# Optimization experiments

Hardware: AMD Instinct MI355X
Metric: run time of the kernel (lower is better)

The kernel has to match this reference:

```python
"""Hybrid diffusion / flow-matching backbone: DEPTH layers of one trunk.

Each layer has two adaLN-modulated pre-RMSNorm sub-layers.
  1. A parallel-branch token mixer. One combined input projection feeds three branches:
     (A) bidirectional gated linear attention (GLA, chunked, low-rank data-dependent decay);
     (B) grouped-query softmax attention with per-head RMS-normalised q/k and 2-D axial rotary
         positions on latent tokens, swept in 128-query blocks;
     (C) centred width-4 depthwise conv followed by a bidirectional RG-LRU.
     Each branch is projected to D_MODEL, the branches are merged with per-channel sigmoid gates
     computed from the normalised input, and one output projection follows.
  2. A dense SwiGLU FFN.
The context sequence is an un-noised prefix that uses the same weights. It is modulated by
SiLU(c_ctx) instead of SiLU(c) and reads only context tokens. Latent tokens read all latent
and all context tokens: the context K/V are appended in the softmax, and the GLA / RG-LRU
latent scans start from the final context state of their own direction.

Inputs:  x (BATCH, SEQ, D_MODEL), c (BATCH, D_MODEL), ctx (BATCH, CTX_LEN, D_MODEL), c_ctx (D_MODEL,),
         per-layer weights stacked along a leading DEPTH axis.
Output:  latent stream (BATCH, SEQ, D_MODEL) after the final RMSNorm.
"""
import jax
import jax.numpy as jnp
from jax import lax
import numpy as np

D_MODEL = 2048
BATCH = 4
SEQ = 2048
DEPTH = 4

GRID_W = 64
CTX_LEN = 256
NORM_EPS = 1e-6
N_MOD = 6

GLA_HEADS = 4
GLA_DK = D_MODEL // 2
GLA_DV = D_MODEL
GLA_HDK = GLA_DK // GLA_HEADS
GLA_HDV = GLA_DV // GLA_HEADS
GLA_RANK = 16
GLA_GATE_NORM = 16.0
GLA_CHUNK = 64

ATT_HEADS = 16
ATT_KV_HEADS = 4
ATT_HD = 128
ATT_GROUP = ATT_HEADS // ATT_KV_HEADS
ATT_Q = ATT_HEADS * ATT_HD
ATT_KV = ATT_KV_HEADS * ATT_HD
Q_BLOCK = 128
ROPE_THETA = 10000.0
ROPE_AXIS_PAIRS = ATT_HD // 4

LRU_W = D_MODEL
LRU_BLOCKS = 16
LRU_BS = LRU_W // LRU_BLOCKS
LRU_C = 8.0
CONV_W = 4
CONV_LEFT = 2

N_BRANCH = 3
FFN_HIDDEN = -(-8 * D_MODEL // (3 * 256)) * 256

SPLITS = (GLA_DK, GLA_DK, GLA_DV, GLA_DV, 2 * GLA_RANK, ATT_Q, ATT_KV, ATT_KV, LRU_W, LRU_W, N_BRANCH * D_MODEL)
N_IN = sum(SPLITS)


def rmsnorm(x, g):
    xf = x.astype(jnp.float32)
    y = xf * lax.rsqrt(jnp.mean(xf * xf, axis=-1, keepdims=True) + NORM_EPS)
    return (y * g.astype(jnp.float32)).astype(x.dtype)


def modulate(x, shift, scale):
    return x * (1 + scale) + shift


def split_cols(p):
    return jnp.split(p, np.cumsum(SPLITS)[:-1].tolist(), axis=-1)


def flip(z):
    return jnp.flip(z, axis=1)


def axial_rope(n_tokens):
    '''cos/sin tables (T, ATT_HD/2): first half of the rotary pairs encode the row, second half the column.'''
    rows = n_tokens // GRID_W
    row = jnp.repeat(jnp.arange(rows, dtype=jnp.float32), GRID_W)
    col = jnp.tile(jnp.arange(GRID_W, dtype=jnp.float32), rows)
    inv = ROPE_THETA ** (-jnp.arange(ROPE_AXIS_PAIRS, dtype=jnp.float32) / ROPE_AXIS_PAIRS)
    ang = jnp.concatenate([row[:, None] * inv, col[:, None] * inv], axis=-1)
    return jnp.cos(ang), jnp.sin(ang)


def apply_rope(x, cos, sin):
    c_ = cos[None, :, None, :].astype(x.dtype)
    s_ = sin[None, :, None, :].astype(x.dtype)
    x1, x2 = x[..., 0::2], x[..., 1::2]
    return jnp.stack([x1 * c_ - x2 * s_, x1 * s_ + x2 * c_], axis=-1).reshape(x.shape)


def gla_scan(q, k, v, log_a, s0):
    '''One directional chunked GLA pass.
    q, k, log_a: (B, T, H, DK); v: (B, T, H, DV); s0: (B, H, DK, DV) float32.
    S_t = diag(a_t) S_{t-1} + k_t^T v_t ; o_t = q_t S_t.  Returns (o (B,T,H,DV), S_T).'''
    B, T, H, _ = q.shape
    n = T // GLA_CHUNK

    def chunks(z):
        return z.astype(jnp.float32).reshape(B, n, GLA_CHUNK, H, z.shape[-1]).transpose(1, 0, 3, 2, 4)

    qc, kc, vc, gc = chunks(q), chunks(k), chunks(v), chunks(log_a)
    b = jnp.cumsum(gc, axis=3)
    b_last = b[:, :, :, -1:, :]
    q_dec = qc * jnp.exp(b)
    k_dec = kc * jnp.exp(b_last - b)
    lower = jnp.tril(jnp.ones((GLA_CHUNK, GLA_CHUNK), dtype=bool))
    att = jnp.einsum('nbhid,nbhjd->nbhij', q_dec, kc * jnp.exp(-b))
    att = jnp.where(lower, att, 0.0)
    o_intra = jnp.einsum('nbhij,nbhjv->nbhiv', att, vc)

    def step(s, xs):
        qd, kd, vv, dl = xs
        o = jnp.einsum('bhid,bhdv->bhiv', qd, s)
        s = s * dl[:, :, 0, :, None] + jnp.einsum('bhjd,bhjv->bhdv', kd, vv)
        return s, o

    s_fin, o_inter = lax.scan(step, s0, (q_dec, k_dec, vc, jnp.exp(b_last)))
    o = (o_intra + o_inter).transpose(1, 0, 3, 2, 4).reshape(B, T, H, v.shape[-1])
    return o.astype(v.dtype), s_fin


def gla_prep(q, k, v, dec, w_decay, b_decay):
    B, T, _ = q.shape
    la = jax.nn.log_sigmoid(
        jnp.einsum('btnr,nrk->btnk', dec.reshape(B, T, 2, GLA_RANK).astype(jnp.float32), w_decay.astype(jnp.float32))
        + b_decay.astype(jnp.float32)) / GLA_GATE_NORM
    la = la.reshape(B, T, 2, GLA_HEADS, GLA_HDK)
    qh = q.reshape(B, T, GLA_HEADS, GLA_HDK) * (GLA_HDK ** -0.5)
    kh = k.reshape(B, T, GLA_HEADS, GLA_HDK)
    vh = v.reshape(B, T, GLA_HEADS, GLA_HDV)
    return qh, kh, vh, la[:, :, 0], la[:, :, 1]


def gla_out(o, r, norm_g):
    B, T = o.shape[:2]
    return rmsnorm(o, norm_g).reshape(B, T, GLA_DV).astype(r.dtype) * jax.nn.silu(r)


def gla_branch(q, k, v, r, dec, cq, ck, cv, cr, cdec, w_decay, b_decay, norm_g, need_ctx):
    qh, kh, vh, lf, lb = gla_prep(q, k, v, dec, w_decay, b_decay)
    cqh, ckh, cvh, clf, clb = gla_prep(cq, ck, cv, cdec, w_decay, b_decay)
    B = q.shape[0]
    s0 = jnp.zeros((B, GLA_HEADS, GLA_HDK, GLA_HDV), jnp.float32)
    oc_f, s_f = gla_scan(cqh, ckh, cvh, clf, s0)
    oc_b, s_b = gla_scan(flip(cqh), flip(ckh), flip(cvh), flip(clb), s0)
    o_f, _ = gla_scan(qh, kh, vh, lf, s_f)
    o_b, _ = gla_scan(flip(qh), flip(kh), flip(vh), flip(lb), s_b)
    out = gla_out(o_f + flip(o_b), r, norm_g)
    out_c = gla_out(oc_f + flip(oc_b), cr, norm_g) if need_ctx else None
    return out, out_c


def gqa_attend(q, k, v):
    s = jnp.einsum('bqkgd,bskd->bkgqs', q.astype(jnp.float32), k.astype(jnp.float32)) * (ATT_HD ** -0.5)
    p = jax.nn.softmax(s, axis=-1)
    return jnp.einsum('bkgqs,bskd->bqkgd', p.astype(v.dtype), v)


def gqa_branch(q, k, v, cq, ck, cv, q_g, k_g, cos, sin, need_ctx):
    B, T, _ = q.shape
    Lc = cq.shape[1]

    def heads(z, n):
        return z.reshape(z.shape[0], z.shape[1], n, ATT_HD)

    qh = apply_rope(rmsnorm(heads(q, ATT_HEADS), q_g), cos, sin)
    kh = apply_rope(rmsnorm(heads(k, ATT_KV_HEADS), k_g), cos, sin)
    vh = heads(v, ATT_KV_HEADS)
    cqh = rmsnorm(heads(cq, ATT_HEADS), q_g)
    ckh = rmsnorm(heads(ck, ATT_KV_HEADS), k_g)
    cvh = heads(cv, ATT_KV_HEADS)
    k_all = jnp.concatenate([kh, ckh], axis=1)
    v_all = jnp.concatenate([vh, cvh], axis=1)
    nb = T // Q_BLOCK
    qb = qh.reshape(B, nb, Q_BLOCK, ATT_KV_HEADS, ATT_GROUP, ATT_HD).transpose(1, 0, 2, 3, 4, 5)
    o = lax.map(lambda blk: gqa_attend(blk, k_all, v_all), qb)
    out = o.transpose(1, 0, 2, 3, 4, 5).reshape(B, T, ATT_Q)
    out_c = None
    if need_ctx:
        out_c = gqa_attend(cqh.reshape(B, Lc, ATT_KV_HEADS, ATT_GROUP, ATT_HD), ckh, cvh).reshape(B, Lc, ATT_Q)
    return out, out_c


def dwconv_centred(x, w, b):
    T = x.shape[1]
    xp = jnp.pad(x, ((0, 0), (CONV_LEFT, CONV_W - 1 - CONV_LEFT), (0, 0)))
    out = b
    for j in range(CONV_W):
        out = out + xp[:, j:j + T] * w[j]
    return out


def _lin_combine(left, right):
    a_l, b_l = left
    a_r, b_r = right
    return a_l * a_r, a_r * b_l + b_r


def rglru_scan(x, w_a, b_a, w_i, b_i, lam, h0, reset_first):
    '''h_t = a_t h_{t-1} + sqrt(1 - a_t^2) (i_t x_t), a_t = sigmoid(lam)^(8 r_t). x (B,T,W), h0 (B,W).'''
    B, T, W = x.shape
    xf = x.astype(jnp.float32)
    xb = xf.reshape(B, T, LRU_BLOCKS, LRU_BS)
    r = jax.nn.sigmoid(jnp.einsum('btnk,nkj->btnj', xb, w_a.astype(jnp.float32)).reshape(B, T, W) + b_a)
    i = jax.nn.sigmoid(jnp.einsum('btnk,nkj->btnj', xb, w_i.astype(jnp.float32)).reshape(B, T, W) + b_i)
    log_a = -LRU_C * r * jax.nn.softplus(-lam.astype(jnp.float32))
    a = jnp.exp(log_a)
    mult = jnp.sqrt(-jnp.expm1(2.0 * log_a))
    if reset_first:
        mult = mult.at[:, 0].set(1.0)
    a_cum, h = lax.associative_scan(_lin_combine, (a, mult * i * xf), axis=1)
    h = h + a_cum * h0[:, None]
    return h.astype(x.dtype), h[:, -1]


def lru_branch(x_lat, y_lat, x_ctx, y_ctx, conv_w, conv_b, w_a, b_a, w_i, b_i, lam, need_ctx):
    xl = dwconv_centred(x_lat, conv_w, conv_b)
    xc = dwconv_centred(x_ctx, conv_w, conv_b)
    h0 = jnp.zeros((x_lat.shape[0], LRU_W), jnp.float32)
    hc_f, s_f = rglru_scan(xc, w_a[0], b_a[0], w_i[0], b_i[0], lam[0], h0, True)
    hc_b, s_b = rglru_scan(flip(xc), w_a[1], b_a[1], w_i[1], b_i[1], lam[1], h0, True)
    hl_f, _ = rglru_scan(xl, w_a[0], b_a[0], w_i[0], b_i[0], lam[0], s_f, False)
    hl_b, _ = rglru_scan(flip(xl), w_a[1], b_a[1], w_i[1], b_i[1], lam[1], s_b, False)
    out = (hl_f + flip(hl_b)) * jax.nn.gelu(y_lat)
    out_c = (hc_f + flip(hc_b)) * jax.nn.gelu(y_ctx) if need_ctx else None
    return out, out_c


def merge_project(o_a, o_b, o_c, gate_logits, b_merge, w_branch, w_out):
    B, T, _ = o_a.shape
    gates = jax.nn.sigmoid(gate_logits.reshape(B, T, N_BRANCH, D_MODEL).astype(jnp.float32) + b_merge)
    proj = jnp.einsum('btnw,nwd->btnd', jnp.stack([o_a, o_b, o_c], axis=2), w_branch)
    merged = jnp.einsum('btnd,btnd->btd', gates.astype(proj.dtype), proj)
    return merged @ w_out


def hybrid_mixer(u, uc, w_in, gla_w_decay, gla_b_decay, gla_norm_g, q_norm_g, k_norm_g,
                 conv_w, conv_b, lru_w_a, lru_b_a, lru_w_i, lru_b_i, lru_lambda,
                 b_merge, w_branch, w_out, cos, sin, need_ctx):
    g_q, g_k, g_v, g_r, g_dec, a_q, a_k, a_v, l_x, l_y, gates = split_cols(u @ w_in)
    cg_q, cg_k, cg_v, cg_r, cg_dec, ca_q, ca_k, ca_v, cl_x, cl_y, cgates = split_cols(uc @ w_in)
    o_gla, oc_gla = gla_branch(g_q, g_k, g_v, g_r, g_dec, cg_q, cg_k, cg_v, cg_r, cg_dec,
                               gla_w_decay, gla_b_decay, gla_norm_g, need_ctx)
    o_att, oc_att = gqa_branch(a_q, a_k, a_v, ca_q, ca_k, ca_v, q_norm_g, k_norm_g, cos, sin, need_ctx)
    o_lru, oc_lru = lru_branch(l_x, l_y, cl_x, cl_y, conv_w, conv_b, lru_w_a, lru_b_a,
                               lru_w_i, lru_b_i, lru_lambda, need_ctx)
    y = merge_project(o_gla, o_att, o_lru, gates, b_merge, w_branch, w_out)
    yc = merge_project(oc_gla, oc_att, oc_lru, cgates, b_merge, w_branch, w_out) if need_ctx else None
    return y, yc


def swiglu(u, w_in, w_out):
    g, up = jnp.split(u @ w_in, 2, axis=-1)
    return (jax.nn.silu(g) * up) @ w_out


def setup_inputs(seed: int = 0) -> dict:
    key = jax.random.key(seed)
    ks = iter(jax.random.split(key, 32))
    f32 = jnp.float32
    D = D_MODEL

    def nrm(shape, scale):
        return jax.random.normal(next(ks), shape, f32) * scale

    u = jax.random.uniform(next(ks), (DEPTH, 2, LRU_W), f32, 0.9, 0.999)
    p = u ** (1.0 / LRU_C)
    return {
        'x': nrm((BATCH, SEQ, D), 1.0),
        'c': nrm((BATCH, D), 1.0),
        'ctx': nrm((BATCH, CTX_LEN, D), 1.0),
        'c_ctx': nrm((D,), 1.0),
        'w_mod': nrm((DEPTH, D, N_MOD * D), 0.5 * D ** -0.5),
        'b_mod': nrm((DEPTH, N_MOD * D), 0.02),
        'norm_mix_g': 1.0 + nrm((DEPTH, D), 0.02),
        'norm_ffn_g': 1.0 + nrm((DEPTH, D), 0.02),
        'w_in': nrm((DEPTH, D, N_IN), D ** -0.5),
        'gla_w_decay': nrm((DEPTH, 2, GLA_RANK, GLA_DK), GLA_RANK ** -0.5),
        'gla_b_decay': nrm((DEPTH, 2, GLA_DK), 0.5),
        'gla_norm_g': 1.0 + nrm((DEPTH, GLA_HDV), 0.02),
        'q_norm_g': 1.0 + nrm((DEPTH, ATT_HD), 0.02),
        'k_norm_g': 1.0 + nrm((DEPTH, ATT_HD), 0.02),
        'conv_w': nrm((DEPTH, CONV_W, LRU_W), CONV_W ** -0.5),
        'conv_b': nrm((DEPTH, LRU_W), 0.02),
        'lru_w_a': nrm((DEPTH, 2, LRU_BLOCKS, LRU_BS, LRU_BS), LRU_BS ** -0.5),
        'lru_b_a': nrm((DEPTH, 2, LRU_W), 0.02),
        'lru_w_i': nrm((DEPTH, 2, LRU_BLOCKS, LRU_BS, LRU_BS), LRU_BS ** -0.5),
        'lru_b_i': nrm((DEPTH, 2, LRU_W), 0.02),
        'lru_lambda': jnp.log(p) - jnp.log1p(-p),
        'b_merge': nrm((DEPTH, N_BRANCH, D), 0.02),
        'w_branch': nrm((DEPTH, N_BRANCH, GLA_DV, D), GLA_DV ** -0.5),
        'w_out': nrm((DEPTH, D, D), D ** -0.5),
        'w_ffn_in': nrm((DEPTH, D, 2 * FFN_HIDDEN), D ** -0.5),
        'w_ffn_out': nrm((DEPTH, FFN_HIDDEN, D), FFN_HIDDEN ** -0.5),
        'final_norm_g': 1.0 + nrm((D,), 0.02),
    }


def reference(x, c, ctx, c_ctx, w_mod, b_mod, norm_mix_g, norm_ffn_g, w_in, gla_w_decay, gla_b_decay,
              gla_norm_g, q_norm_g, k_norm_g, conv_w, conv_b, lru_w_a, lru_b_a, lru_w_i, lru_b_i,
              lru_lambda, b_merge, w_branch, w_out, w_ffn_in, w_ffn_out, final_norm_g):
    T = x.shape[1]
    cos, sin = axial_rope(T)
    sc = jax.nn.silu(c)
    scc = jax.nn.silu(c_ctx)
    h, hc = x, ctx
    for l in range(DEPTH):
        need_ctx = l < DEPTH - 1
        m = sc @ w_mod[l] + b_mod[l]
        mc = scc @ w_mod[l] + b_mod[l]
        sh1, s1, g1, sh2, s2, g2 = [z[:, None] for z in jnp.split(m, N_MOD, axis=-1)]
        csh1, cs1, cg1, csh2, cs2, cg2 = jnp.split(mc, N_MOD, axis=-1)
        u = modulate(rmsnorm(h, norm_mix_g[l]), sh1, s1)
        uc = modulate(rmsnorm(hc, norm_mix_g[l]), csh1, cs1)
        y, yc = hybrid_mixer(u, uc, w_in[l], gla_w_decay[l], gla_b_decay[l], gla_norm_g[l],
                             q_norm_g[l], k_norm_g[l], conv_w[l], conv_b[l], lru_w_a[l], lru_b_a[l],
                             lru_w_i[l], lru_b_i[l], lru_lambda[l], b_merge[l], w_branch[l], w_out[l],
                             cos, sin, need_ctx)
        h = h + g1 * y
        h = h + g2 * swiglu(modulate(rmsnorm(h, norm_ffn_g[l]), sh2, s2), w_ffn_in[l], w_ffn_out[l])
        if need_ctx:
            hc = hc + cg1 * yc
            hc = hc + cg2 * swiglu(modulate(rmsnorm(hc, norm_ffn_g[l]), csh2, cs2), w_ffn_in[l], w_ffn_out[l])
    return rmsnorm(h, final_norm_g)
```

## Files before the change

### kernel.hip

```cpp
#include <hip/hip_runtime.h>
#include <hip/hip_bf16.h>
#include <cstdio>
#include <cstdint>
#define LAS __attribute__((address_space(3)))
#define GAS __attribute__((address_space(1)))
namespace pg8 {
#define PG8_LAS __attribute__((address_space(3)))
typedef unsigned short bf16_t;
typedef short bf16x8 __attribute__((ext_vector_type(8)));
typedef float f32x4 __attribute__((ext_vector_type(4)));
typedef unsigned u32x4 __attribute__((ext_vector_type(4)));
constexpr int BM = 256, BK = 64, HALF = 128, HTB = HALF * BK * 2  , STAGE_BYTES = 8 * HTB, NXCD = 8, WGM = 8;

__host__ __device__ __forceinline__ int lds_byte(int r, int c) { const int st = (r >> 4) * 2 + (c >> 5), rr = r & 15, cc = c & 31, ob = rr * 64 + cc * 2; return st * 1024 + (ob ^ (((ob >> 9) & 1) << 5)); }
__host__ __device__ __forceinline__ void stage_rc(int b, int& R, int& C) { const int st = b / 1024, sb = b % 1024, swz = sb ^ (((sb >> 9) & 1) << 5); R = (st >> 1) * 16 + swz / 64; C = (st & 1) * 32 + (swz % 64) / 2; }
__host__ __device__ __forceinline__ int perm32(int rho) { const int n = rho >> 4, i = rho & 15; return 8 * (i >> 2) + 4 * n + (i & 3); }

struct Unit { int pm, pn; };
struct Gemm { const bf16_t* A; const bf16_t* Bt; int M, N, K; };

struct StaticOrder {
    int nM, nN, nwg, G, c;
    __host__ __device__ void init(int M, int N, int G_, int c_) { nM = M / BM; nN = N / BM; nwg = nM * nN; G = G_; c = c_; }
    __host__ __device__ bool next(int i, Unit& u) const {
        const long L = (long)i * G + c; if (L >= nwg) return false;
        int wgid = (int)L; { const int q = nwg / NXCD, r = nwg % NXCD, xcd = wgid % NXCD, off = wgid / NXCD; wgid = (xcd < r ? xcd * (q + 1) : r * (q + 1) + (xcd - r) * q) + off; }
        const int nig = WGM * nN, gid = wgid / nig, fm = gid * WGM, gsz = (nM - fm) < WGM ? (nM - fm) : WGM;
        u.pm = fm + ((wgid % nig) % gsz); u.pn = (wgid % nig) / gsz; return true;
    }
    __device__ __forceinline__ void a_ready(const Unit&) const {}
    __device__ __forceinline__ void done(const Unit&) const {}
};

__device__ __forceinline__ unsigned cvt_pk_bf16(float lo, float hi) { unsigned r; asm volatile("v_cvt_pk_bf16_f32 %0, %1, %2" : "=v"(r) : "v"(lo), "v"(hi)); return r; }
template <class Epi, class Sched, bool ALIGN_EPI = false, bool SP2 = false>
__device__ __forceinline__ void gemm_phase(PG8_LAS unsigned char* lds, const Gemm g, const Sched& S, const Epi& E) {
    int tid_ = threadIdx.x; asm volatile("" : "+v"(tid_));
    const int tid = tid_, wid = __builtin_amdgcn_readfirstlane(tid >> 6), lane = tid & 63, wr = wid >> 2, wc = wid & 3, fr = lane & 15, fq = lane >> 4;
    const int K = g.K, nt = K / BK;
    unsigned voffA[2], voffB[2];
#pragma unroll
    for (int i = 0; i < 2; ++i) { int R, C; stage_rc(tid * 16 + i * 8192, R, C); const int Rb = Epi::PERM ? ((R & ~31) + perm32(R & 31)) : R;
        voffA[i] = (unsigned)(R * K + C) * 2u; voffB[i] = (unsigned)(Rb * K + C) * 2u; }
    const size_t kstep = (size_t)(BK * 2);
    const size_t hstep = (size_t)HALF * K * 2;
    const size_t tstep = 2 * hstep;
    const unsigned ldsw = (unsigned)wid * 1024u;
    const int aoff = lds_byte(wr * 64 + fr, fq * 8), boff = lds_byte(wc * 32 + fr, fq * 8);
#define PG8_SA(b, h) (((b) * 2 + (h)) * HTB)
#define PG8_SB(b, h) ((4 + (b) * 2 + (h)) * HTB)
#define PG8_STAGE(bufoff, gbase, voff) do { _Pragma("unroll") for (int _i = 0; _i < 2; ++_i) \
        __builtin_amdgcn_global_load_lds((const unsigned*)((const char*)(gbase) + (voff)[_i]), (PG8_LAS unsigned*)(lds + (bufoff) + ldsw + _i * 8192), 16, 0, 0); } while (0)
#define PG8_LDA(dst, b, h) do { _Pragma("unroll") for (int m = 0; m < 4; ++m) _Pragma("unroll") for (int k = 0; k < 2; ++k) dst[m][k] = *(const PG8_LAS bf16x8*)(lds + PG8_SA(b, h) + aoff + m * 2048 + k * 1024); } while (0)
#define PG8_LDB(dst, b, h) do { _Pragma("unroll") for (int n = 0; n < 2; ++n) _Pragma("unroll") for (int k = 0; k < 2; ++k) dst[n][k] = *(const PG8_LAS bf16x8*)(lds + PG8_SB(b, h) + boff + n * 2048 + k * 1024); } while (0)
#define PG8_MMA(ai, bj, At, Bt) do { __builtin_amdgcn_s_setprio(1); _Pragma("unroll") for (int m = 0; m < 4; ++m) _Pragma("unroll") for (int n = 0; n < 2; ++n) _Pragma("unroll") for (int k = 0; k < 2; ++k) \
        acc[ai][bj][m][n] = __builtin_amdgcn_mfma_f32_16x16x32_bf16(Bt[n][k], At[m][k], acc[ai][bj][m][n], 0, 0, 0); __builtin_amdgcn_s_setprio(0); } while (0)
#define PG8_WAIT_V(n) asm volatile("s_waitcnt vmcnt(" #n ")" ::: "memory")
#define PG8_WAIT_L(n) asm volatile("s_waitcnt lgkmcnt(" #n ")" ::: "memory")
#define PG8_BAR __builtin_amdgcn_s_barrier()
#define PG8_SCHED __builtin_amdgcn_sched_barrier(0)
    Unit cur, nxt; int ui = 0;
    if (!S.next(0, cur)) return;
    f32x4 acc[2][2][4][2];
#pragma unroll
    for (int a = 0; a < 2; ++a)
#pragma unroll
        for (int b = 0; b < 2; ++b)
#pragma unroll
            for (int m = 0; m < 4; ++m)
#pragma unroll
                for (int n = 0; n < 2; ++n) acc[a][b][m][n] = (f32x4){0.f, 0.f, 0.f, 0.f};
    bf16x8 At[4][2], B0[2][2], B1[2][2];
    const char* cA = (const char*)g.A + (size_t)cur.pm * tstep; const char* cB = (const char*)g.Bt + (size_t)cur.pn * tstep;
    S.a_ready(cur);
    if constexpr (SP2) {
        PG8_STAGE(PG8_SB(0, 0), cB, voffB); PG8_STAGE(PG8_SB(0, 1), cB + hstep, voffB); PG8_STAGE(PG8_SA(0, 0), cA, voffA); PG8_STAGE(PG8_SA(0, 1), cA + hstep, voffA);
        if (wr == 1) PG8_BAR;
        PG8_WAIT_V(2); PG8_BAR;
        PG8_STAGE(PG8_SB(1, 0), cB + kstep, voffB); PG8_STAGE(PG8_SA(1, 0), cA + kstep, voffA); PG8_STAGE(PG8_SB(1, 1), cB + hstep + kstep, voffB);
        PG8_WAIT_V(6); PG8_BAR;
    } else {
        PG8_STAGE(PG8_SB(0, 0), cB, voffB); PG8_STAGE(PG8_SA(0, 0), cA, voffA); PG8_STAGE(PG8_SB(0, 1), cB + hstep, voffB); PG8_STAGE(PG8_SA(0, 1), cA + hstep, voffA);
        if (wr == 1) PG8_BAR;
        PG8_WAIT_V(4); PG8_BAR;
        PG8_STAGE(PG8_SB(1, 0), cB + kstep, voffB); PG8_STAGE(PG8_SA(1, 0), cA + kstep, voffA); PG8_STAGE(PG8_SB(1, 1), cB + hstep + kstep, voffB);
        PG8_WAIT_V(6); PG8_BAR;
    }
    for (;;) {
        const bool has_next = S.next(ui + 1, nxt);
        const char* nA = has_next ? (const char*)g.A + (size_t)nxt.pm * tstep : cA; const char* nB = has_next ? (const char*)g.Bt + (size_t)nxt.pn * tstep : cB;
        for (int t = 0; t < nt; t += 2) {
            const bool last = (t == nt - 2);
            const char* a1 = cA + (size_t)(t + 1) * kstep;
            const char* a2 = last ? nA : cA + (size_t)(t + 2) * kstep; const char* b2 = last ? nB : cB + (size_t)(t + 2) * kstep;
            const char* a3 = a2 + kstep; const char* b3 = b2 + kstep;
            if (last && has_next) S.a_ready(nxt);
            if constexpr (SP2) {
            PG8_LDB(B0, 0, 0); PG8_LDB(B1, 0, 1); PG8_SCHED; PG8_LDA(At, 0, 0); PG8_STAGE(PG8_SA(1, 1), a1 + hstep, voffA);
            PG8_WAIT_V(8); PG8_WAIT_L(0); PG8_BAR; PG8_MMA(0, 0, At, B0); PG8_MMA(0, 1, At, B1); PG8_BAR; PG8_SCHED;
            PG8_LDA(At, 0, 1); PG8_STAGE(PG8_SB(0, 0), b2, voffB); PG8_STAGE(PG8_SB(0, 1), b2 + hstep, voffB); PG8_STAGE(PG8_SA(0, 0), a2, voffA);
            PG8_WAIT_V(8); PG8_WAIT_L(0); PG8_BAR; PG8_MMA(1, 0, At, B0); PG8_MMA(1, 1, At, B1); PG8_BAR; PG8_SCHED;
            PG8_LDB(B0, 1, 0); PG8_LDB(B1, 1, 1); PG8_SCHED; PG8_LDA(At, 1, 0); PG8_STAGE(PG8_SA(0, 1), a2 + hstep, voffA);
            PG8_WAIT_V(8); PG8_WAIT_L(0); PG8_BAR; PG8_MMA(0, 0, At, B0); PG8_MMA(0, 1, At, B1); PG8_BAR; PG8_SCHED;
            PG8_LDA(At, 1, 1); PG8_STAGE(PG8_SB(1, 0), b3, voffB); PG8_STAGE(PG8_SB(1, 1), b3 + hstep, voffB); PG8_STAGE(PG8_SA(1, 0), a3, voffA);
            PG8_WAIT_V(8); PG8_WAIT_L(0); PG8_BAR; PG8_MMA(1, 0, At, B0); PG8_MMA(1, 1, At, B1); PG8_BAR; PG8_SCHED;
            } else {
            PG8_LDB(B0, 0, 0); PG8_SCHED; PG8_LDA(At, 0, 0); PG8_STAGE(PG8_SA(1, 1), a1 + hstep, voffA);
            PG8_WAIT_L(8); PG8_BAR; PG8_WAIT_L(0); PG8_MMA(0, 0, At, B0); PG8_BAR; PG8_SCHED;
            PG8_LDB(B1, 0, 1); PG8_STAGE(PG8_SB(0, 0), b2, voffB);
            PG8_BAR; PG8_WAIT_L(0); PG8_MMA(0, 1, At, B1); PG8_BAR;
            PG8_LDA(At, 0, 1); PG8_STAGE(PG8_SA(0, 0), a2, voffA);
            PG8_BAR; PG8_WAIT_L(0); PG8_MMA(1, 0, At, B0); PG8_BAR; PG8_SCHED;
            PG8_STAGE(PG8_SB(0, 1), b2 + hstep, voffB);
            PG8_WAIT_V(6); PG8_BAR; PG8_MMA(1, 1, At, B1); PG8_BAR;
            PG8_LDB(B0, 1, 0); PG8_SCHED; PG8_LDA(At, 1, 0); PG8_STAGE(PG8_SA(0, 1), a2 + hstep, voffA);
            PG8_WAIT_L(8); PG8_BAR; PG8_WAIT_L(0); PG8_MMA(0, 0, At, B0); PG8_BAR; PG8_SCHED;
            PG8_LDB(B1, 1, 1); PG8_STAGE(PG8_SB(1, 0), b3, voffB);
            PG8_BAR; PG8_WAIT_L(0); PG8_MMA(0, 1, At, B1); PG8_BAR;
            PG8_LDA(At, 1, 1); PG8_STAGE(PG8_SA(1, 0), a3, voffA);
            PG8_BAR; PG8_WAIT_L(0); PG8_MMA(1, 0, At, B0); PG8_BAR; PG8_SCHED;
            PG8_STAGE(PG8_SB(1, 1), b3 + hstep, voffB);
            PG8_WAIT_V(6); PG8_BAR; PG8_MMA(1, 1, At, B1); PG8_BAR;
            }
        }
        if constexpr (ALIGN_EPI) { if (wr == 0) PG8_BAR; }
        if constexpr (!Epi::AFTER_DRAIN) { E(acc, cur, wr, wc, fr, fq); S.done(cur); }
        if (!has_next) break;
#pragma unroll
        for (int a = 0; a < 2; ++a)
#pragma unroll
            for (int b = 0; b < 2; ++b)
#pragma unroll
                for (int m = 0; m < 4; ++m)
#pragma unroll
                    for (int n = 0; n < 2; ++n) acc[a][b][m][n] = (f32x4){0.f, 0.f, 0.f, 0.f};
        cur = nxt; cA = nA; cB = nB; ++ui;
        if constexpr (ALIGN_EPI) { if (wr == 1) PG8_BAR; }
    }
    PG8_WAIT_V(0);
    if constexpr (!ALIGN_EPI) { if (wr == 0) PG8_BAR; }
    PG8_BAR;
    if constexpr (Epi::AFTER_DRAIN) { E.fused(acc, cur, wr, wc, fr, fq, lds, wid, lane); S.done(cur); }
#undef PG8_SA
#undef PG8_SB
#undef PG8_STAGE
#undef PG8_LDA
#undef PG8_LDB
#undef PG8_MMA
#undef PG8_WAIT_V
#undef PG8_WAIT_L
#undef PG8_BAR
#undef PG8_SCHED
}
}
#define XB_TMO      128
#define XB_XCNT(j)  (256  + 64 * (j))
#define XB_XSUB(j)  (1280 + 64 * (j))
#define XB_XGEN(j)  (2304 + 64 * (j))
#define XB_TOP      3328
#define XB_TOPGEN   3392
#define XCD_BAR_WORDS 3456
#define XB_SPIN_CAP (1u << 18)

__device__ __forceinline__ unsigned xb_ld(unsigned* p)              { return __hip_atomic_load(p, __ATOMIC_RELAXED, __HIP_MEMORY_SCOPE_AGENT); }
__device__ __forceinline__ unsigned xb_add(unsigned* p, unsigned v) { return __hip_atomic_fetch_add(p, v, __ATOMIC_RELAXED, __HIP_MEMORY_SCOPE_AGENT); }
__device__ __forceinline__ unsigned xb_xcc_id() { return (unsigned)__builtin_amdgcn_s_getreg((3 << 11) | 20) & 0xFu; }
#define XB_SPIN(cond, bar) do { unsigned _sp = 0; while (cond) { __builtin_amdgcn_s_sleep(1); \
    if ((++_sp & 255u) == 0u) { if (xb_ld(&(bar)[XB_TMO])) break; if (_sp > XB_SPIN_CAP) { atomicAdd(&(bar)[XB_TMO], 1u); break; } } } } while (0)

struct XcdBarrier {
    unsigned* bar; unsigned x;
    volatile LAS unsigned* st;
};

__device__ __forceinline__ XcdBarrier xcd_barrier_post(unsigned* bar, volatile LAS unsigned* st) {
    XcdBarrier b; b.bar = bar; b.x = xb_xcc_id(); b.st = st;
    if (threadIdx.x == 0) (void)xb_add(&bar[XB_XCNT(b.x)], 1u);
    return b;
}
__device__ __forceinline__ void xcd_barrier_complete(unsigned* bar, unsigned x, unsigned& nloc, unsigned& nx) {
    const unsigned G = gridDim.x * gridDim.y * gridDim.z;
    unsigned sum, cnt, mine, sp = 0u;
    for (;;) {
        sum = 0u; cnt = 0u; mine = 0u;
#pragma unroll
        for (unsigned j = 0; j < 16; ++j) { const unsigned c = xb_ld(&bar[XB_XCNT(j)]); sum += c; cnt += (c > 0u) ? 1u : 0u; mine = (j == x) ? c : mine; }
        if (sum == G) break;
        __builtin_amdgcn_s_sleep(1);
        if ((++sp & 255u) == 0u) { if (xb_ld(&bar[XB_TMO])) break; if (sp > XB_SPIN_CAP) { atomicAdd(&bar[XB_TMO], 1u); break; } }
    }
    nloc = mine > 0u ? mine : 1u; nx = cnt > 0u ? cnt : 1u;
}

__device__ __forceinline__ void xcd_barrier(const XcdBarrier& b) {
    asm volatile("s_waitcnt vmcnt(0)" ::: "memory");
    __syncthreads();
    if (threadIdx.x == 0) {
        unsigned* bar = b.bar;
        __builtin_amdgcn_s_waitcnt(0);
        unsigned nloc = b.st[0], nx = b.st[1];
        if (nloc == 0u) { xcd_barrier_complete(bar, b.x, nloc, nx); b.st[0] = nloc; b.st[1] = nx; }
        const unsigned old = xb_add(&bar[XB_XSUB(b.x)], 1u);
        const unsigned gen = old / nloc;
        if (old + 1u == (gen + 1u) * nloc) {
            __builtin_amdgcn_fence(__ATOMIC_RELEASE, "agent");
            asm volatile("s_waitcnt vmcnt(0)" ::: "memory");
            const unsigned og = xb_add(&bar[XB_TOP], 1u);
            const unsigned tg = og / nx;
            if (og + 1u == (tg + 1u) * nx) xb_add(&bar[XB_TOPGEN], 1u);
            else XB_SPIN(xb_ld(&bar[XB_TOPGEN]) == tg, bar);
            __builtin_amdgcn_fence(__ATOMIC_ACQUIRE, "agent");
            xb_add(&bar[XB_XGEN(b.x)], 1u);
            asm volatile("s_waitcnt vmcnt(0)" ::: "memory");
        } else {
            XB_SPIN(xb_ld(&bar[XB_XGEN(b.x)]) == gen, bar);
            __builtin_amdgcn_fence(__ATOMIC_ACQUIRE, "agent");
            asm volatile("s_waitcnt vmcnt(0)" ::: "memory");
        }
    }
    __syncthreads();
}
#ifndef PH_MASK
#define PH_MASK 0xFFFFFFFFu
#endif
#define EN(k) (((PH_MASK) >> (k)) & 1u)
namespace mk {
typedef unsigned short bf16;
typedef short bf16x8 __attribute__((ext_vector_type(8)));
typedef short s16x4 __attribute__((ext_vector_type(4)));
typedef float f32x2 __attribute__((ext_vector_type(2)));
typedef float f32x4 __attribute__((ext_vector_type(4)));
typedef float f32x16 __attribute__((ext_vector_type(16)));
typedef unsigned u32x2 __attribute__((ext_vector_type(2)));
typedef unsigned u32x4 __attribute__((ext_vector_type(4)));

constexpr int D = 2048, NB = 4, TL = 2048, LC = 256, TT = 2304, M = NB * TT, DEPTH = 4;
constexpr int NIN = 19488, NP = 19456, NINP = 19712, FF = 5632, NF1 = 11264;
constexpr int C_GQ = 0, C_GK = 1024, C_GV = 2048, C_GR = 4096, C_AQ = 6144, C_AK = 8192, C_AV = 8704, C_LX = 9216, C_LY = 11264, C_GATE = 13312;
constexpr float EPS = 1e-6f;
constexpr int NWAVES = 8, NTHR = 512;

enum { I_X = 0, I_C, I_CTX, I_CCTX, I_WMOD, I_BMOD, I_NMIX, I_NFFN, I_WIN, I_GWD, I_GBD, I_GNG, I_QNG, I_KNG, I_CW, I_CB, I_LWA, I_LBA, I_LWI, I_LBI, I_LAM, I_BMERGE, I_WBR, I_WOUT,
       I_WF1, I_WF2, I_FNG, N_INPUTS };

constexpr size_t MiB = 1u << 20;
constexpr size_t WS_CTL = 0, CTL_ZERO_BYTES = 1 * MiB;
constexpr size_t WS_MOD = 1 * MiB, WS_ROPE = 2 * MiB, WS_DEC = 4 * MiB, WS_DL = 6 * MiB, WS_WL = 8 * MiB;
constexpr size_t WS_WIN = 16 * MiB, WIN_L = 77 * MiB;
constexpr size_t WS_WBR = 324 * MiB, WBR_L = 24 * MiB;
constexpr size_t WS_WOUT = 420 * MiB, WOUT_L = 8 * MiB;
constexpr size_t WS_WF1 = 452 * MiB, WF1_L = 44 * MiB;
constexpr size_t WS_WF2 = 628 * MiB, WF2_L = 22 * MiB;
constexpr size_t WS_H = 716 * MiB, WS_U = 788 * MiB, WS_PROJ = 824 * MiB;
constexpr size_t WS_QD = 1166 * MiB, QD_ONE = 18 * MiB;
constexpr size_t WS_OF = 1274 * MiB, WS_OB = 1310 * MiB;
constexpr size_t WS_LA = 1346 * MiB, ACT36 = 36 * MiB;
constexpr size_t WS_HS = 1490 * MiB;
constexpr size_t WS_OBR = 1562 * MiB;
constexpr size_t WS_MF = 1670 * MiB, WS_MG = 1742 * MiB, WS_ACT = 1778 * MiB, WS_END = 1877 * MiB;
static_assert((size_t)NINP * D * 2 == WIN_L && (size_t)M * NP * 2 == 342 * MiB && (size_t)M * D * 4 == 72 * MiB && (size_t)M * FF * 2 == 99 * MiB, "ws map");
constexpr int CW_BAR = 4096;

constexpr int LDS_MAIN = 155648, MISC_OFF = LDS_MAIN, LDS_BYTES = LDS_MAIN + 256;

__device__ __forceinline__ float bf2f(unsigned v) { return __uint_as_float(v << 16); }
__device__ __forceinline__ float bflo(unsigned v) { return __uint_as_float(v << 16); }
__device__ __forceinline__ float bfhi(unsigned v) { return __uint_as_float(v & 0xffff0000u); }
typedef __bf16 bf16x2_t __attribute__((ext_vector_type(2)));
__device__ __forceinline__ unsigned pk2(float lo, float hi) { f32x2 v = {lo, hi}; bf16x2_t b = __builtin_convertvector(v, bf16x2_t); return __builtin_bit_cast(unsigned, b); }
__device__ __forceinline__ bf16 f2bf(float f) { return (bf16)(pk2(f, 0.f) & 0xffffu); }
__device__ __forceinline__ float wave_sum(float v) {
#pragma unroll
    for (int o = 1; o < 64; o <<= 1) v += __shfl_xor(v, o);
    return v;
}
__device__ __forceinline__ float sigmoidf_(float x) { return 1.0f / (1.0f + __expf(-x)); }
__device__ __forceinline__ float siluf_(float x) { return x / (1.0f + __expf(-x)); }
__device__ __forceinline__ float gelu_tanh(float x) { const float u = 1.5957691216f * (x + 0.044715f * x * x * x); return x / (1.0f + __expf(-u)); }
__device__ __forceinline__ int crow(int r, int hi) { return (r & 3) + 8 * (r >> 2) + 4 * hi; }
#define MFMA32(a, b, c) __builtin_amdgcn_mfma_f32_32x32x16_bf16((a), (b), (c), 0, 0, 0)
#define MFMA16(a, b, c) __builtin_amdgcn_mfma_f32_16x16x32_bf16((a), (b), (c), 0, 0, 0)
typedef short v4i16_t __attribute__((ext_vector_type(4)));
__device__ __forceinline__ s16x4 vtr(LAS unsigned char* p) { return __builtin_bit_cast(s16x4, __builtin_amdgcn_ds_read_tr16_b64_v4i16((LAS v4i16_t*)p)); }
__device__ __forceinline__ bf16x8 cat8(s16x4 lo, s16x4 hi) { return __builtin_shufflevector(lo, hi, 0, 1, 2, 3, 4, 5, 6, 7); }

struct KArgs { const float* in[N_INPUTS]; float* out; unsigned char* ws; int ph_lo, ph_hi; };
struct Frame {
    LAS unsigned char* lds;
    int tid, lane, wave, vcu, G;
    const KArgs* ka;
    unsigned char* ws;
};
__device__ __forceinline__ void refresh(Frame& F) { int t = threadIdx.x; asm volatile("" : "+v"(t)); F.tid = t; F.lane = t & 63; F.wave = __builtin_amdgcn_readfirstlane(t >> 6); }
}

namespace pg8 {
__device__ __forceinline__ float ep_sigmoid(float x) { return 1.0f / (1.0f + __expf(-x)); }
struct EpiProj {
    static constexpr bool PERM = true, AFTER_DRAIN = false;
    bf16_t* P; float* DEC;
    __device__ __forceinline__ void operator()(const f32x4 (&acc)[2][2][4][2], const Unit& u, int wr, int wc, int fr, int fq) const {
        const int row0 = u.pm * BM + wr * 64 + fr;
        if (u.pn < 76) {
            const int col0 = u.pn * BM + wc * 32 + 8 * fq;
#pragma unroll
            for (int ai = 0; ai < 2; ++ai)
#pragma unroll
                for (int m = 0; m < 4; ++m) { bf16_t* rowp = P + (size_t)(row0 + ai * HALF + m * 16) * mk::NP + col0;
#pragma unroll
                    for (int bj = 0; bj < 2; ++bj) { const f32x4 v0 = acc[ai][bj][m][0], v1 = acc[ai][bj][m][1];
                        u32x4 w; w.x = cvt_pk_bf16(v0[0], v0[1]); w.y = cvt_pk_bf16(v0[2], v0[3]); w.z = cvt_pk_bf16(v1[0], v1[1]); w.w = cvt_pk_bf16(v1[2], v1[3]);
                        *(u32x4*)(rowp + bj * HALF) = w; } }
        } else if (wc == 0) {
#pragma unroll
            for (int ai = 0; ai < 2; ++ai)
#pragma unroll
                for (int m = 0; m < 4; ++m) { float* rp = DEC + (size_t)(row0 + ai * HALF + m * 16) * 32 + 8 * fq;
                    *(f32x4*)rp = acc[ai][0][m][0]; *(f32x4*)(rp + 4) = acc[ai][0][m][1]; }
        }
    }
};
struct EpiBranch {
    static constexpr bool PERM = true, AFTER_DRAIN = false;
    const bf16_t* P; const float* bmerge; float* MF; bf16_t* MG;
    __device__ __forceinline__ void operator()(const f32x4 (&acc)[2][2][4][2], const Unit& u, int wr, int wc, int fr, int fq) const {
        const int n = u.pn >> 3, pn = u.pn & 7, pm = u.pm - 36 * n;
        const int row0 = pm * BM + wr * 64 + fr, col0 = pn * BM + wc * 32 + 8 * fq;
        f32x4 bm[2][2];
#pragma unroll
        for (int bj = 0; bj < 2; ++bj)
#pragma unroll
            for (int q = 0; q < 2; ++q) bm[bj][q] = *(const f32x4*)(bmerge + n * 2048 + col0 + bj * HALF + 4 * q);
#pragma unroll
        for (int ai = 0; ai < 2; ++ai)
#pragma unroll
            for (int m = 0; m < 4; ++m) { const size_t row = (size_t)(row0 + ai * HALF + m * 16);
#pragma unroll
                for (int bj = 0; bj < 2; ++bj) { const int col = col0 + bj * HALF;
                    const u32x4 gl = *(const u32x4*)(P + row * mk::NP + mk::C_GATE + n * 2048 + col);
                    f32x4 g0, g1;
                    g0[0] = __uint_as_float(gl.x << 16); g0[1] = __uint_as_float(gl.x & 0xffff0000u); g0[2] = __uint_as_float(gl.y << 16); g0[3] = __uint_as_float(gl.y & 0xffff0000u);
                    g1[0] = __uint_as_float(gl.z << 16); g1[1] = __uint_as_float(gl.z & 0xffff0000u); g1[2] = __uint_as_float(gl.w << 16); g1[3] = __uint_as_float(gl.w & 0xffff0000u);
                    f32x4 v0, v1;
#pragma unroll
                    for (int e = 0; e < 4; ++e) { v0[e] = acc[ai][bj][m][0][e] * ep_sigmoid(g0[e] + bm[bj][0][e]); v1[e] = acc[ai][bj][m][1][e] * ep_sigmoid(g1[e] + bm[bj][1][e]); }
                    float* mf = MF + row * 2048 + col;
                    if (n == 0) { *(f32x4*)mf = v0; *(f32x4*)(mf + 4) = v1; }
                    else if (n == 1) { *(f32x4*)mf = *(const f32x4*)mf + v0; *(f32x4*)(mf + 4) = *(const f32x4*)(mf + 4) + v1; }
                    else { v0 = *(const f32x4*)mf + v0; v1 = *(const f32x4*)(mf + 4) + v1;
                        u32x4 w; w.x = cvt_pk_bf16(v0[0], v0[1]); w.y = cvt_pk_bf16(v0[2], v0[3]); w.z = cvt_pk_bf16(v1[0], v1[1]); w.w = cvt_pk_bf16(v1[2], v1[3]);
                        *(u32x4*)(MG + row * 2048 + col) = w; } } }
    }
};
struct EpiRes {
    static constexpr bool PERM = false, AFTER_DRAIN = false;
    float* H; const float* gate;
    __device__ __forceinline__ void operator()(const f32x4 (&acc)[2][2][4][2], const Unit& u, int wr, int wc, int fr, int fq) const {
        const int b = u.pm / 9, rt = (u.pm - 9 * b) < 8 ? b : 4;
        const int row0 = u.pm * BM + wr * 64 + fr, col0 = u.pn * BM + wc * 32 + 4 * fq;
        f32x4 gv[2][2];
#pragma unroll
        for (int bj = 0; bj < 2; ++bj)
#pragma unroll
            for (int n = 0; n < 2; ++n) gv[bj][n] = *(const f32x4*)(gate + rt * 12288 + col0 + bj * HALF + n * 16);
#pragma unroll
        for (int ai = 0; ai < 2; ++ai)
#pragma unroll
            for (int m = 0; m < 4; ++m) { float* hp = H + (size_t)(row0 + ai * HALF + m * 16) * 2048 + col0;
#pragma unroll
                for (int bj = 0; bj < 2; ++bj)
#pragma unroll
                    for (int n = 0; n < 2; ++n) { float* p = hp + bj * HALF + n * 16; *(f32x4*)p = *(const f32x4*)p + gv[bj][n] * acc[ai][bj][m][n]; } }
    }
};
struct EpiSwiglu {
    static constexpr bool PERM = true, AFTER_DRAIN = false;
    bf16_t* ACT;
    __device__ __forceinline__ void operator()(const f32x4 (&acc)[2][2][4][2], const Unit& u, int wr, int wc, int fr, int fq) const {
        const int row0 = u.pm * BM + wr * 64 + fr, col0 = u.pn * HALF + wc * 32 + 8 * fq;
#pragma unroll
        for (int ai = 0; ai < 2; ++ai)
#pragma unroll
            for (int m = 0; m < 4; ++m) { float v[8];
#pragma unroll
                for (int n = 0; n < 2; ++n)
#pragma unroll
                    for (int e = 0; e < 4; ++e) { const float g = acc[ai][0][m][n][e], up = acc[ai][1][m][n][e]; v[4 * n + e] = g / (1.0f + __expf(-g)) * up; }
                u32x4 w; w.x = cvt_pk_bf16(v[0], v[1]); w.y = cvt_pk_bf16(v[2], v[3]); w.z = cvt_pk_bf16(v[4], v[5]); w.w = cvt_pk_bf16(v[6], v[7]);
                *(u32x4*)(ACT + (size_t)(row0 + ai * HALF + m * 16) * mk::FF + col0) = w; }
    }
};
struct BranchOrder {
    StaticOrder so;
    __device__ void init(int G, int c) { so.init(mk::M, 2048, G, c); }
    __device__ bool next(int i, Unit& u) const { const int it = i / 3, n = i - 3 * it; if (!so.next(it, u)) return false; u.pm += 36 * n; u.pn += 8 * n; return true; }
    __device__ __forceinline__ void a_ready(const Unit&) const {}
    __device__ __forceinline__ void done(const Unit&) const {}
};
}

namespace att {
using namespace mk;
constexpr int DH = 128, NW = 8, QBLK = 32, KVBLK = 64;
constexpr float SCALE = 0.088388347648318440f;
constexpr float THR = 8.f;
constexpr int LDQ = NP, LDK = NP, LDO = D;
constexpr int SHM_V = KVBLK * DH * 2, SHM_K = KVBLK * DH * 2, SHM_ATTN = 2 * SHM_V + 2 * SHM_K + NW * 64 * 4;
#define KSWZ(row, colB) ((row) * 256 + ((colB) ^ (((row) & 7) << 4)))
#define SBAR() __builtin_amdgcn_sched_barrier(0)
__device__ __forceinline__ unsigned cvtpk(float lo, float hi) { unsigned r; asm volatile("v_cvt_pk_bf16_f32 %0, %1, %2" : "=v"(r) : "v"(lo), "v"(hi)); return r; }
__device__ __forceinline__ void partialSM(f32x16& p0, f32x16& p1, float& m_reg, float& mn, float& alpha) {
  constexpr float C = SCALE * 1.4426950408889634f;
  float pmax = p0[0];
#pragma unroll
  for (int r = 1; r < 16; ++r) pmax = fmaxf(pmax, p0[r]);
#pragma unroll
  for (int r = 0; r < 16; ++r) pmax = fmaxf(pmax, p1[r]);
  { auto rr = __builtin_amdgcn_permlane32_swap(__float_as_uint(pmax), __float_as_uint(pmax), false, false);
    pmax = fmaxf(__uint_as_float(rr[0]), __uint_as_float(rr[1])); }
  if (__builtin_expect(__all(pmax - m_reg <= THR / SCALE), 1)) { mn = m_reg; alpha = 1.f; }
  else { mn = fmaxf(m_reg, pmax); alpha = __builtin_amdgcn_exp2f((m_reg - mn) * C); m_reg = mn; }
  float mnC = -mn * C;
#pragma unroll
  for (int r = 0; r < 16; ++r) p0[r] = fmaf(p0[r], C, mnC);
#pragma unroll
  for (int r = 0; r < 16; ++r) p1[r] = fmaf(p1[r], C, mnC);
#pragma unroll
  for (int r = 0; r < 16; ++r) p0[r] = __builtin_amdgcn_exp2f(p0[r]);
}
__device__ __forceinline__ void finishSM(f32x16& p0, f32x16& p1, float alpha, float& l_reg, bf16x8& pa0, bf16x8& pa1, bf16x8& pa2, bf16x8& pa3) {
#pragma unroll
  for (int r = 0; r < 16; ++r) p1[r] = __builtin_amdgcn_exp2f(p1[r]);
  float ps = 0;
#pragma unroll
  for (int r = 0; r < 16; ++r) ps += p0[r];
#pragma unroll
  for (int r = 0; r < 16; ++r) ps += p1[r];
  { auto rr = __builtin_amdgcn_permlane32_swap(__float_as_uint(ps), __float_as_uint(ps), false, false);
    ps = __uint_as_float(rr[0]) + __uint_as_float(rr[1]); }
  l_reg = l_reg * alpha + ps;
#define PK4(P, BASE, OUT) do { unsigned a0 = cvtpk(P[BASE + 0], P[BASE + 1]), a1 = cvtpk(P[BASE + 2], P[BASE + 3]);   \
    unsigned b0 = cvtpk(P[BASE + 4], P[BASE + 5]), b1 = cvtpk(P[BASE + 6], P[BASE + 7]);                              \
    auto r0 = __builtin_amdgcn_permlane32_swap(a0, b0, false, false); auto r1 = __builtin_amdgcn_permlane32_swap(a1, b1, false, false); \
    u32x4 w = {r0[0], r1[0], r0[1], r1[1]}; OUT = *reinterpret_cast<bf16x8*>(&w); } while (0)
  PK4(p0, 0, pa0); PK4(p0, 8, pa1); PK4(p1, 0, pa2); PK4(p1, 8, pa3);
#undef PK4
}
__device__ __forceinline__ void qkt(f32x16& p0, f32x16& p1, const bf16* Ks, const bf16x8* qr, int r32, int hi) {
  p0 = f32x16{}; p1 = f32x16{};
#pragma unroll
  for (int d0 = 0; d0 < 8; ++d0) { int cb = (d0 * 16 + hi * 8) * 2;
    bf16x8 b0 = *reinterpret_cast<const bf16x8*>((const char*)Ks + KSWZ(r32, cb));
    bf16x8 b1 = *reinterpret_cast<const bf16x8*>((const char*)Ks + KSWZ(32 + r32, cb));
    p0 = MFMA32(b0, qr[d0], p0);
    p1 = MFMA32(b1, qr[d0], p1); }
}
__device__ __forceinline__ int v_st(int k, int c) { const int kk = (k & ~0xC) | ((k & 4) << 1) | ((k & 8) >> 1); return ((kk >> 3) * 4 + (c >> 5)) * 512 + ((kk & 7) * 32 + (c & 31)) * 2; }
__device__ __forceinline__ int v_rd_base(int lane) { return ((lane & 3) << 3) | (((lane >> 2) & 3) << 6) | (((lane >> 4) & 1) << 5) | (((lane >> 5) & 1) << 8); }
constexpr int v_rd_off(int d0, int ks, int half) { return d0 * 512 + ks * 4096 + half * 2048; }
template <int OFF> __device__ __forceinline__ s16x4 tr_read(int vb) {
  s16x4 r; asm volatile("ds_read_b64_tr_b16 %0, %1 offset:%2" : "=&v"(r) : "v"(vb), "i"(OFF) : "memory"); return r;
}
template <int D0> __device__ __forceinline__ void pv_one(f32x16& od, int vb, bf16x8 pa0, bf16x8 pa1, bf16x8 pa2, bf16x8 pa3) {
  const s16x4 l0 = tr_read<v_rd_off(D0, 0, 0)>(vb), h0 = tr_read<v_rd_off(D0, 0, 1)>(vb), l1 = tr_read<v_rd_off(D0, 1, 0)>(vb), h1 = tr_read<v_rd_off(D0, 1, 1)>(vb);
  const s16x4 l2 = tr_read<v_rd_off(D0, 2, 0)>(vb), h2 = tr_read<v_rd_off(D0, 2, 1)>(vb), l3 = tr_read<v_rd_off(D0, 3, 0)>(vb), h3 = tr_read<v_rd_off(D0, 3, 1)>(vb);
  asm volatile("s_waitcnt lgkmcnt(0)" ::: "memory"); SBAR();
#define PK(L, H) (bf16x8){L[0], L[1], L[2], L[3], H[0], H[1], H[2], H[3]}
  od = MFMA32(pa0, PK(l0, h0), od);
  od = MFMA32(pa1, PK(l1, h1), od);
  od = MFMA32(pa2, PK(l2, h2), od);
  od = MFMA32(pa3, PK(l3, h3), od);
#undef PK
}
__device__ __forceinline__ void pv_d0(f32x16* o, int vb, bf16x8 pa0, bf16x8 pa1, bf16x8 pa2, bf16x8 pa3) {
  pv_one<0>(o[0], vb, pa0, pa1, pa2, pa3); pv_one<1>(o[1], vb, pa0, pa1, pa2, pa3); pv_one<2>(o[2], vb, pa0, pa1, pa2, pa3); pv_one<3>(o[3], vb, pa0, pa1, pa2, pa3);
}
__device__ __forceinline__ void attn_dense_body(const bf16* __restrict__ Qb, const bf16* __restrict__ Kh, const bf16* __restrict__ Vh, bf16* __restrict__ Ob, int seq, char* lds) {
  int tid_ = threadIdx.x; asm volatile("" : "+v"(tid_));
  const int tid = tid_, wid = tid >> 6, lane = tid & 63, r32 = lane & 31, hi = lane >> 5;
  bf16* V_lds = (bf16*)lds; bf16* K_lds = (bf16*)(lds + 2 * SHM_V);
  float* ws = (float*)(lds + 2 * SHM_V + 2 * SHM_K) + wid * 64; float* li_l = ws; float* al_l = ws + 32;
  float m_reg = -1e30f, l_reg = 0; f32x16 o[4] = {}; bf16x8 qr[8];
  const bf16* Qw = Qb + (long)(wid * QBLK + r32) * LDQ + hi * 8;
#pragma unroll
  for (int d0 = 0; d0 < 8; ++d0) qr[d0] = *reinterpret_cast<const bf16x8*>(Qw + d0 * 16);
  const int sr = tid >> 4, sc = (tid & 15) * 8, vst0 = v_st(sr, sc), vst1 = v_st(32 + sr, sc);
  const int vb0 = (int)(uintptr_t)V_lds + v_rd_base(lane);
  struct { bf16x8 vs0, vs1, ks0, ks1; } sr_[2];
  const unsigned go0 = (unsigned)(sr * LDK + sc), go1 = (unsigned)((32 + sr) * LDK + sc);
#define SLOAD(i, k0) do { const bf16* vb_ = Vh + (long)(k0) * LDK; const bf16* kb_ = Kh + (long)(k0) * LDK; \
    sr_[i].vs0 = *reinterpret_cast<const bf16x8*>(vb_ + go0); sr_[i].vs1 = *reinterpret_cast<const bf16x8*>(vb_ + go1); \
    sr_[i].ks0 = *reinterpret_cast<const bf16x8*>(kb_ + go0); sr_[i].ks1 = *reinterpret_cast<const bf16x8*>(kb_ + go1); } while (0)
#define SWRITE(b, i) do { *(bf16x8*)((char*)V_lds + (b) * SHM_V + vst0) = sr_[i].vs0;          \
    *(bf16x8*)((char*)V_lds + (b) * SHM_V + vst1) = sr_[i].vs1; int kc = sc * 2;               \
    *(bf16x8*)((char*)K_lds + (b) * SHM_K + KSWZ(sr, kc)) = sr_[i].ks0;                       \
    *(bf16x8*)((char*)K_lds + (b) * SHM_K + KSWZ(32 + sr, kc)) = sr_[i].ks1; } while (0)
#define SWAIT() asm volatile("s_waitcnt vmcnt(4)" ::: "memory")
#define RESC(a) do { if (__any((a) < 1.f)) { if (hi == 0) al_l[r32] = (a); asm volatile("s_waitcnt lgkmcnt(0)" ::: "memory"); \
    _Pragma("unroll") for (int d = 0; d < 4; ++d) _Pragma("unroll") for (int r = 0; r < 16; ++r) o[d][r] *= al_l[crow(r, hi)]; } } while (0)
  f32x16 pA0, pA1, pB0, pB1; float mnA, mnB, alA, alB; bf16x8 pa0, pa1, pa2, pa3; const int NT = seq / KVBLK;
  constexpr int SE = 0, SO = 1;
  SLOAD(SE, 0); asm volatile("s_waitcnt vmcnt(0)" ::: "memory"); SWRITE(0, SE); __syncthreads();
  qkt(pA0, pA1, K_lds, qr, r32, hi); partialSM(pA0, pA1, m_reg, mnA, alA);
  SLOAD(SO, KVBLK); if (2 < NT) SLOAD(SE, 2 * KVBLK);
  SWAIT(); SWRITE(1, SO); __syncthreads();
  for (int j = 1; j + 1 < NT; j += 2) {
    SBAR(); qkt(pB0, pB1, (bf16*)((char*)K_lds + SHM_K), qr, r32, hi);
    finishSM(pA0, pA1, alA, l_reg, pa0, pa1, pa2, pa3); SBAR();
    SLOAD(SO, (j + 2) * KVBLK); SBAR();
    pv_d0(o, vb0, pa0, pa1, pa2, pa3); partialSM(pB0, pB1, m_reg, mnB, alB);
    __syncthreads(); SWAIT(); SWRITE(0, SE);
    RESC(alB); __syncthreads();
    SBAR(); qkt(pA0, pA1, K_lds, qr, r32, hi);
    finishSM(pB0, pB1, alB, l_reg, pa0, pa1, pa2, pa3); SBAR();
    if (j + 3 < NT) SLOAD(SE, (j + 3) * KVBLK); SBAR();
    pv_d0(o, vb0 + (int)SHM_V, pa0, pa1, pa2, pa3); partialSM(pA0, pA1, m_reg, mnA, alA);
    __syncthreads(); SWAIT(); SWRITE(1, SO);
    RESC(alA); __syncthreads();
  }
  SBAR(); qkt(pB0, pB1, (bf16*)((char*)K_lds + SHM_K), qr, r32, hi);
  finishSM(pA0, pA1, alA, l_reg, pa0, pa1, pa2, pa3); SBAR();
  pv_d0(o, vb0, pa0, pa1, pa2, pa3); partialSM(pB0, pB1, m_reg, mnB, alB);
  __syncthreads(); RESC(alB);
  finishSM(pB0, pB1, alB, l_reg, pa0, pa1, pa2, pa3); SBAR();
  pv_d0(o, vb0 + (int)SHM_V, pa0, pa1, pa2, pa3);
  if (hi == 0) li_l[r32] = l_reg; asm volatile("s_waitcnt lgkmcnt(0)" ::: "memory");
  float rli[16];
#pragma unroll
  for (int r = 0; r < 16; ++r) rli[r] = __builtin_amdgcn_rcpf(li_l[crow(r, hi)]);
  bf16* Ow = Ob + (long)(wid * QBLK) * LDO; const unsigned oo = (unsigned)(4 * hi * LDO + r32);
#pragma unroll
  for (int r = 0; r < 16; ++r) { const unsigned off = oo + (unsigned)(((r & 3) + 8 * (r >> 2)) * LDO);
#pragma unroll
    for (int d0 = 0; d0 < 4; ++d0) Ow[off + d0 * 32] = f2bf(o[d0][r] * rli[r]); }
#undef SLOAD
#undef SWRITE
#undef SWAIT
#undef RESC
}
}

namespace mk {
#define LDS_WAIT() asm volatile("s_waitcnt lgkmcnt(0)" ::: "memory")

__device__ __forceinline__ void transpose_item(const float* W, size_t ldw, bf16* WT, size_t Kd, int k0, int nsrc0, int ndst0, LAS float* scr, int lane) {
#pragma unroll 8
    for (int i = 0; i < 32; ++i) { const int kk = 2 * i + (lane >> 5); scr[kk * 33 + (lane & 31)] = W[(size_t)(k0 + kk) * ldw + nsrc0 + (lane & 31)]; }
    LDS_WAIT(); asm volatile("" ::: "memory");
    const int c = lane & 7;
#pragma unroll
    for (int j = 0; j < 4; ++j) { const int n = (lane >> 3) + 8 * j; const LAS float* s = scr + (8 * c) * 33 + n;
        u32x4 o; o.x = pk2(s[0 * 33], s[1 * 33]); o.y = pk2(s[2 * 33], s[3 * 33]); o.z = pk2(s[4 * 33], s[5 * 33]); o.w = pk2(s[6 * 33], s[7 * 33]);
        *(u32x4*)(WT + (size_t)(ndst0 + n) * Kd + k0 + 8 * c) = o; }
    LDS_WAIT(); asm volatile("" ::: "memory");
}
constexpr int IT_WIN = 32 * 609, IT_WBR = 3 * 32 * 64, IT_WOUT = 32 * 64, IT_WF1 = 32 * 352, IT_WF2 = 88 * 64, IT_LRU = 512;
constexpr int IT_LAYER = IT_WIN + IT_WBR + IT_WOUT + IT_WF1 + IT_WF2 + IT_LRU;

__device__ __forceinline__ void phase_prologue(Frame& F) {
    refresh(F);
    const int gw = F.vcu * NWAVES + F.wave, NGW = F.G * NWAVES, lane = F.lane;
    LAS float* scr = (LAS float*)(F.lds + F.wave * 16384);
    unsigned char* ws = F.ws;
    for (int it = gw; it < DEPTH * IT_LAYER; it += NGW) {
        const int l = it / IT_LAYER; int r = it - l * IT_LAYER;
        if (r < IT_WIN) { const int kb = r / 609, nb = r - kb * 609, ns = 32 * nb; const int nd = ns < 6144 ? ns : (ns < 6176 ? 19456 + (ns - 6144) : ns - 32);
            transpose_item(F.ka->in[I_WIN] + (size_t)l * D * NIN, NIN, (bf16*)(ws + WS_WIN + l * WIN_L), D, 64 * kb, ns, nd, scr, lane); continue; }
        r -= IT_WIN;
        if (r < IT_WBR) { const int n = r / 2048, rr = r - n * 2048, kb = rr >> 6, nb = rr & 63;
            transpose_item(F.ka->in[I_WBR] + ((size_t)l * 3 + n) * D * D, D, (bf16*)(ws + WS_WBR + l * WBR_L), D, 64 * kb, 32 * nb, n * 2048 + 32 * nb, scr, lane); continue; }
        r -= IT_WBR;
        if (r < IT_WOUT) { const int kb = r >> 6, nb = r & 63;
            transpose_item(F.ka->in[I_WOUT] + (size_t)l * D * D, D, (bf16*)(ws + WS_WOUT + l * WOUT_L), D, 64 * kb, 32 * nb, 32 * nb, scr, lane); continue; }
        r -= IT_WOUT;
        if (r < IT_WF1) { const int kb = r / 352, nb = r - kb * 352, ns = 32 * nb; const int up = ns >= FF ? 1 : 0, j = ns - up * FF; const int nd = (j >> 7) * 256 + up * 128 + (j & 127);
            transpose_item(F.ka->in[I_WF1] + (size_t)l * D * NF1, NF1, (bf16*)(ws + WS_WF1 + l * WF1_L), D, 64 * kb, ns, nd, scr, lane); continue; }
        r -= IT_WF1;
        if (r < IT_WF2) { const int kb = r >> 6, nb = r & 63;
            transpose_item(F.ka->in[I_WF2] + (size_t)l * FF * D, D, (bf16*)(ws + WS_WF2 + l * WF2_L), FF, 64 * kb, 32 * nb, 32 * nb, scr, lane); continue; }
        r -= IT_WF2;
        {
            const int sub = r & 7, mat = r >> 3, gate = mat & 1, n = (mat >> 1) & 15, dir = mat >> 5, kb = sub >> 2, nb = sub & 3;
            const float* W = (gate ? F.ka->in[I_LWI] : F.ka->in[I_LWA]) + (((size_t)l * 2 + dir) * 16 + n) * 128 * 128;
            transpose_item(W, 128, ((bf16*)(F.ws + WS_WL)) + ((size_t)l * 16 + n) * 512 * 128, 128, 64 * kb, 32 * nb, (dir * 2 + gate) * 128 + 32 * nb, scr, lane); }
    }
    for (int i = gw * 64 + lane; i < DEPTH * 224 * 256; i += NGW * 64) { const int l = i / (224 * 256), r = i - l * 224 * 256;
        *(u32x4*)((bf16*)(ws + WS_WIN + l * WIN_L) + (size_t)NIN * D + (size_t)r * 8) = (u32x4){0u, 0u, 0u, 0u}; }
    for (int row = gw; row < M; row += NGW) { const int b = row / TT, t = row - b * TT;
        const f32x4* src = (const f32x4*)(t < TL ? F.ka->in[I_X] + ((size_t)b * TL + t) * D : F.ka->in[I_CTX] + ((size_t)b * LC + (t - TL)) * D);
        f32x4* dst = (f32x4*)(((float*)(F.ws + WS_H)) + (size_t)row * D);
#pragma unroll
        for (int j = 0; j < 8; ++j) dst[lane + 64 * j] = src[lane + 64 * j]; }
    for (int i = gw * 64 + lane; i < TL * 64; i += NGW * 64) { const int t = i >> 6, p = i & 63; const int rr = t >> 6, cc = t & 63;
        const float inv = exp2f(-(float)(p & 31) * (13.287712379549449f / 32.0f)); const float ang = (float)(p < 32 ? rr : cc) * inv;
        ((float*)(F.ws + WS_ROPE))[i] = cosf(ang); ((float*)(F.ws + WS_ROPE))[TL * 64 + i] = sinf(ang); }
    __syncthreads();
    LAS float* SC = (LAS float*)F.lds; LAS float* RED = (LAS float*)(F.lds + 40960);
    for (int i = F.tid; i < 5 * D; i += NTHR) { const int rt = i / D, k = i - rt * D; const float c = rt < 4 ? F.ka->in[I_C][rt * D + k] : F.ka->in[I_CCTX][k]; SC[i] = siluf_(c); }
    __syncthreads();
    for (int u = F.vcu; u < DEPTH * 192; u += F.G) { const int l = u / 192, cb = u - l * 192; const int cg = F.tid & 15, ks = F.tid >> 4;
        const float* wp = F.ka->in[I_WMOD] + ((size_t)l * D + ks * 64) * (6 * D) + cb * 64 + cg * 4;
        f32x4 a0 = {0, 0, 0, 0}, a1 = a0, a2 = a0, a3 = a0, a4 = a0;
#pragma unroll 8
        for (int k = 0; k < 64; ++k) { const f32x4 w = *(const f32x4*)(wp + (size_t)k * (6 * D)); const int kk = ks * 64 + k;
            a0 += SC[kk] * w; a1 += SC[D + kk] * w; a2 += SC[2 * D + kk] * w; a3 += SC[3 * D + kk] * w; a4 += SC[4 * D + kk] * w; }
        *(LAS f32x4*)(RED + (ks * 5 + 0) * 64 + cg * 4) = a0; *(LAS f32x4*)(RED + (ks * 5 + 1) * 64 + cg * 4) = a1; *(LAS f32x4*)(RED + (ks * 5 + 2) * 64 + cg * 4) = a2;
        *(LAS f32x4*)(RED + (ks * 5 + 3) * 64 + cg * 4) = a3; *(LAS f32x4*)(RED + (ks * 5 + 4) * 64 + cg * 4) = a4;
        __syncthreads();
        if (F.tid < 320) { const int rt = F.tid >> 6, c = F.tid & 63; float s = F.ka->in[I_BMOD][(size_t)l * 6 * D + cb * 64 + c];
#pragma unroll 8
            for (int k2 = 0; k2 < 32; ++k2) s += RED[(k2 * 5 + rt) * 64 + c];
            ((float*)(F.ws + WS_MOD))[((size_t)l * 5 + rt) * (6 * D) + cb * 64 + c] = s; }
        __syncthreads();
    }
}

__device__ __forceinline__ void phase_norm(Frame& F, int l, const float* gain, int i_shift, int i_scale) {
    refresh(F);
    const int gw = F.vcu * NWAVES + F.wave, NGW = F.G * NWAVES, lane = F.lane;
    for (int row = gw; row < M; row += NGW) { const int b = row / TT, t = row - b * TT, rt = t < TL ? b : 4;
        const f32x4* hp = (const f32x4*)(((float*)(F.ws + WS_H)) + (size_t)row * D); f32x4 v[8]; float ss = 0.f;
#pragma unroll
        for (int j = 0; j < 8; ++j) { v[j] = hp[lane + 64 * j]; ss += (v[j].x * v[j].x + v[j].y * v[j].y) + (v[j].z * v[j].z + v[j].w * v[j].w); }
        const float rstd = 1.0f / sqrtf(wave_sum(ss) * (1.0f / D) + EPS);
        const float* mod = ((float*)(F.ws + WS_MOD)) + ((size_t)l * 5 + rt) * (6 * D);
        u32x2* up = (u32x2*)(((bf16*)(F.ws + WS_U)) + (size_t)row * D);
#pragma unroll
        for (int j = 0; j < 8; ++j) { const int c4 = lane + 64 * j; const f32x4 g = ((const f32x4*)gain)[c4], sc = ((const f32x4*)(mod + i_scale * D))[c4], sh = ((const f32x4*)(mod + i_shift * D))[c4];
            const f32x4 o = (v[j] * rstd * g) * (sc + 1.0f) + sh; u32x2 w; w.x = pk2(o.x, o.y); w.y = pk2(o.z, o.w); up[c4] = w; } }
}
__device__ __forceinline__ void phase_final(Frame& F) {
    refresh(F);
    const int gw = F.vcu * NWAVES + F.wave, NGW = F.G * NWAVES, lane = F.lane; const float* gain = F.ka->in[I_FNG];
    for (int idx = gw; idx < NB * TL; idx += NGW) { const int b = idx / TL, t = idx - b * TL; const size_t row = (size_t)b * TT + t;
        const f32x4* hp = (const f32x4*)(((float*)(F.ws + WS_H)) + row * D); f32x4 v[8]; float ss = 0.f;
#pragma unroll
        for (int j = 0; j < 8; ++j) { v[j] = hp[lane + 64 * j]; ss += (v[j].x * v[j].x + v[j].y * v[j].y) + (v[j].z * v[j].z + v[j].w * v[j].w); }
        const float rstd = 1.0f / sqrtf(wave_sum(ss) * (1.0f / D) + EPS);
        f32x4* op = (f32x4*)(F.ka->out + (size_t)idx * D);
#pragma unroll
        for (int j = 0; j < 8; ++j) { const int c4 = lane + 64 * j; op[c4] = v[j] * rstd * ((const f32x4*)gain)[c4]; } }
}

__device__ __forceinline__ void prep_attn(Frame& F, int l) {
    refresh(F);
    const int gw = F.vcu * NWAVES + F.wave, NGW = F.G * NWAVES, lane = F.lane;
    const float gq0 = F.ka->in[I_QNG][l * 128 + 2 * lane], gq1 = F.ka->in[I_QNG][l * 128 + 2 * lane + 1], gk0 = F.ka->in[I_KNG][l * 128 + 2 * lane], gk1 = F.ka->in[I_KNG][l * 128 + 2 * lane + 1];
    for (int row = gw; row < M; row += NGW) { const int t = row % TT; const bool lat = t < TL;
        unsigned* base = (unsigned*)(((bf16*)(F.ws + WS_PROJ)) + (size_t)row * NP + C_AQ) + lane;
        float cs = 1.f, sn = 0.f; if (lat) { cs = ((float*)(F.ws + WS_ROPE))[t * 64 + lane]; sn = ((float*)(F.ws + WS_ROPE))[TL * 64 + t * 64 + lane]; }
        unsigned x[20];
#pragma unroll
        for (int h = 0; h < 20; ++h) x[h] = base[h * 64];
#pragma unroll
        for (int h = 0; h < 20; ++h) { const float x1 = bflo(x[h]), x2 = bfhi(x[h]); const float ss = wave_sum(x1 * x1 + x2 * x2);
            const float rstd = 1.0f / sqrtf(ss * (1.0f / 128.0f) + EPS); const float y1 = x1 * rstd * (h < 16 ? gq0 : gk0), y2 = x2 * rstd * (h < 16 ? gq1 : gk1);
            base[h * 64] = pk2(y1 * cs - y2 * sn, y1 * sn + y2 * cs); } }
}
__device__ __forceinline__ void prep_gla(Frame& F, int l) {
    refresh(F);
    LAS float* DECs = (LAS float*)F.lds;
    const int tid = F.tid, dir = tid >> 8, cp = tid & 255;
    for (int u = F.vcu; u < 288; u += F.G) { const int b = u / 72, rem = u - b * 72, c = rem >> 1, half = rem & 1; const size_t R0 = (size_t)b * TT + 64 * c;
        __syncthreads();
        *(LAS f32x4*)(DECs + tid * 4) = *(const f32x4*)(((float*)(F.ws + WS_DEC)) + R0 * 32 + tid * 4);
        __syncthreads();
        const int k0 = half * 512 + 2 * cp;
        f32x2 wv[16];
#pragma unroll
        for (int r = 0; r < 16; ++r) wv[r] = *(const f32x2*)(F.ka->in[I_GWD] + (((size_t)l * 2 + dir) * 16 + r) * 1024 + k0);
        const f32x2 bd = *(const f32x2*)(F.ka->in[I_GBD] + ((size_t)l * 2 + dir) * 1024 + k0);
        f32x2 run = {0.f, 0.f};
#define GLA_LA(t_, la_) do { f32x2 z = bd; _Pragma("unroll") for (int r = 0; r < 16; ++r) z += DECs[(t_) * 32 + dir * 16 + r] * wv[r]; \
            la_.x = (fminf(z.x, 0.f) - __logf(1.0f + __expf(-fabsf(z.x)))) * 0.0625f; la_.y = (fminf(z.y, 0.f) - __logf(1.0f + __expf(-fabsf(z.y)))) * 0.0625f; } while (0)
#pragma unroll 4
        for (int i = 0; i < 64; ++i) { const int t = dir ? 63 - i : i; f32x2 la; GLA_LA(t, la); run += la; }
        const f32x2 tot = run;
        { f32x2 dl; dl.x = __expf(tot.x); dl.y = __expf(tot.y); *(f32x2*)(((float*)(F.ws + WS_DL)) + ((size_t)dir * 144 + b * 36 + c) * 1024 + k0) = dl; }
        bf16* QDp = ((bf16*)(F.ws + WS_QD)) + (size_t)dir * M * 1024; bf16* KNp = ((bf16*)(F.ws + WS_QD)) + (size_t)(2 + dir) * M * 1024; bf16* KDp = ((bf16*)(F.ws + WS_QD)) + (size_t)(4 + dir) * M * 1024;
        run = (f32x2){0.f, 0.f};
#pragma unroll 4
        for (int i = 0; i < 64; ++i) { const int t = dir ? 63 - i : i; const size_t row = R0 + t; f32x2 la; GLA_LA(t, la); run += la;
            const unsigned q2 = *(const unsigned*)(((bf16*)(F.ws + WS_PROJ)) + row * NP + C_GQ + k0), k2 = *(const unsigned*)(((bf16*)(F.ws + WS_PROJ)) + row * NP + C_GK + k0);
            const float e0 = __expf(run.x), e1 = __expf(run.y), n0 = __expf(-run.x), n1 = __expf(-run.y), d0 = __expf(tot.x - run.x), d1 = __expf(tot.y - run.y);
            const float q0 = bflo(q2) * 0.0625f, q1 = bfhi(q2) * 0.0625f, kk0 = bflo(k2), kk1 = bfhi(k2);
            *(unsigned*)(QDp + row * 1024 + k0) = pk2(q0 * e0, q1 * e1);
            *(unsigned*)(KNp + row * 1024 + k0) = pk2(kk0 * n0, kk1 * n1);
            *(unsigned*)(KDp + row * 1024 + k0) = pk2(kk0 * d0, kk1 * d1); }
#undef GLA_LA
    }
}
__device__ __forceinline__ void prep_lru(Frame& F, int l) {
    refresh(F);
    constexpr int XBS = 272, XFS = 528, O_XF = 64 * XBS;
    LAS unsigned char* lds = F.lds;
    const int tid = F.tid, lane = F.lane, wv = F.wave, i16 = lane & 15, g4 = lane >> 4;
    const int n = F.vcu & 15, slot = F.vcu >> 4, nslot = F.G >> 4;
    bf16x8 Bf[4][4];
#pragma unroll
    for (int gi = 0; gi < 4; ++gi)
#pragma unroll
        for (int ks = 0; ks < 4; ++ks) Bf[gi][ks] = *(const bf16x8*)(((bf16*)(F.ws + WS_WL)) + (((size_t)l * 16 + n) * 512 + gi * 128 + 16 * wv + i16) * 128 + 32 * ks + 8 * g4);
    const int C = 128 * n + 16 * wv + i16;
    float ba[2], bi[2], sp8[2];
#pragma unroll
    for (int d = 0; d < 2; ++d) { ba[d] = F.ka->in[I_LBA][((size_t)l * 2 + d) * D + C]; bi[d] = F.ka->in[I_LBI][((size_t)l * 2 + d) * D + C];
        const float lam = F.ka->in[I_LAM][((size_t)l * 2 + d) * D + C]; sp8[d] = 8.0f * (fmaxf(-lam, 0.f) + __logf(1.0f + __expf(-fabsf(lam)))); }
    const int cgp = tid & 15, tk = tid >> 4; const int cch = 128 * n + 8 * cgp;
    for (int tt = slot; tt < M / 64; tt += nslot) { const int R0 = 64 * tt, b = R0 / TT, tq = R0 - b * TT;
        const int seq_lo = tq < TL ? b * TT : b * TT + TL, seq_hi = tq < TL ? b * TT + TL : (b + 1) * TT;
        f32x4 cw[4][2], cbv[2];
#pragma unroll
        for (int j = 0; j < 4; ++j) { cw[j][0] = *(const f32x4*)(F.ka->in[I_CW] + ((size_t)l * 4 + j) * D + cch); cw[j][1] = *(const f32x4*)(F.ka->in[I_CW] + ((size_t)l * 4 + j) * D + cch + 4); }
        cbv[0] = *(const f32x4*)(F.ka->in[I_CB] + (size_t)l * D + cch); cbv[1] = *(const f32x4*)(F.ka->in[I_CB] + (size_t)l * D + cch + 4);
#pragma unroll
        for (int q = 0; q < 2; ++q) { const int tok = tk + 32 * q, row = R0 + tok; f32x4 a0 = cbv[0], a1 = cbv[1];
#pragma unroll
            for (int j = 0; j < 4; ++j) { const int rr = row + j - 2; u32x4 xv = {0u, 0u, 0u, 0u};
                if (rr >= seq_lo && rr < seq_hi) xv = *(const u32x4*)(((bf16*)(F.ws + WS_PROJ)) + (size_t)rr * NP + C_LX + cch);
                f32x4 x0 = {bflo(xv.x), bfhi(xv.x), bflo(xv.y), bfhi(xv.y)}, x1 = {bflo(xv.z), bfhi(xv.z), bflo(xv.w), bfhi(xv.w)};
                a0 += cw[j][0] * x0; a1 += cw[j][1] * x1; }
            *(LAS f32x4*)(lds + O_XF + tok * XFS + cgp * 32) = a0; *(LAS f32x4*)(lds + O_XF + tok * XFS + cgp * 32 + 16) = a1;
            u32x4 w; w.x = pk2(a0.x, a0.y); w.y = pk2(a0.z, a0.w); w.z = pk2(a1.x, a1.y); w.w = pk2(a1.z, a1.w);
            *(LAS u32x4*)(lds + tok * XBS + cgp * 16) = w; }
        __syncthreads();
        f32x4 acc[4][4];
#pragma unroll
        for (int tb = 0; tb < 4; ++tb)
#pragma unroll
            for (int gi = 0; gi < 4; ++gi) acc[tb][gi] = (f32x4){0.f, 0.f, 0.f, 0.f};
#pragma unroll
        for (int tb = 0; tb < 4; ++tb)
#pragma unroll
            for (int ks = 0; ks < 4; ++ks) { const bf16x8 a = *(const LAS bf16x8*)(lds + (16 * tb + i16) * XBS + (32 * ks + 8 * g4) * 2);
#pragma unroll
                for (int gi = 0; gi < 4; ++gi) acc[tb][gi] = MFMA16(a, Bf[gi][ks], acc[tb][gi]); }
        const int first0 = b * TT + TL, first1 = b * TT + TL + LC - 1;
#pragma unroll
        for (int tb = 0; tb < 4; ++tb)
#pragma unroll
            for (int rg = 0; rg < 4; ++rg) { const int tok = 16 * tb + 4 * g4 + rg, row = R0 + tok; const float x = *(const LAS float*)(lds + O_XF + tok * XFS + (16 * wv + i16) * 4);
#pragma unroll
                for (int d = 0; d < 2; ++d) { const float r = sigmoidf_(acc[tb][2 * d][rg] + ba[d]), ig = sigmoidf_(acc[tb][2 * d + 1][rg] + bi[d]);
                    const float la = -r * sp8[d], a = __expf(la); float mult = sqrtf(fmaxf(1.0f - a * a, 0.f)); if (row == (d ? first1 : first0)) mult = 1.0f;
                    ((bf16*)(F.ws + WS_LA))[((size_t)d * M + row) * D + C] = f2bf(la); ((bf16*)(F.ws + WS_LA))[((size_t)(2 + d) * M + row) * D + C] = f2bf(mult * ig * x); } }
        __syncthreads();
    }
}

__device__ __forceinline__ void gla_unit(Frame& F, int unit) {
    refresh(F);
    constexpr int QS = 528, KS = 576, AS = 144;
    constexpr int O_QD = 0, O_KN = 33792, O_KD = 67584, O_V = 104448, O_ATT = 141312, O_DL = 150528;
    LAS unsigned char* lds = F.lds;
    const int tid = F.tid, lane = F.lane, wv = F.wave, r32 = lane & 31, hh = lane >> 5, i16 = lane & 15, g4 = lane >> 4;
    const int b = unit >> 4, hd = (unit >> 2) & 3, dir = (unit >> 1) & 1, half = unit & 1;
    const bf16* gQD = ((bf16*)(F.ws + WS_QD)) + (size_t)dir * M * 1024 + hd * 256; const bf16* gKN = ((bf16*)(F.ws + WS_QD)) + (size_t)(2 + dir) * M * 1024 + hd * 256; const bf16* gKD = ((bf16*)(F.ws + WS_QD)) + (size_t)(4 + dir) * M * 1024 + hd * 256;
    const bf16* gV = ((bf16*)(F.ws + WS_PROJ)) + C_GV + hd * 512 + half * 256;
    bf16* gO = (dir ? ((bf16*)(F.ws + WS_OB)) : ((bf16*)(F.ws + WS_OF))) + hd * 512 + half * 256 + 32 * wv;
    const float* gDL = ((float*)(F.ws + WS_DL)) + ((size_t)dir * 144 + b * 36) * 1024 + hd * 256;
    f32x16 S[8];
#pragma unroll
    for (int i = 0; i < 8; ++i) S[i] = f32x16{};
    for (int s = 0; s < 36; ++s) {
        const int c = dir ? 35 - s : (s < 4 ? 32 + s : s - 4); const size_t R0 = (size_t)b * TT + 64 * c;
        { const unsigned vq = (unsigned)((tid >> 5) * 1024 + 8 * (tid & 31)), vv = (unsigned)((tid >> 5) * NP + 8 * (tid & 31));
          LAS unsigned char* lq = lds + (tid >> 5) * QS + 16 * (tid & 31); LAS unsigned char* lk = lds + (tid >> 5) * KS + 16 * (tid & 31);
#pragma unroll
          for (int i = 0; i < 4; ++i) {
            const bf16* bq = gQD + (R0 + 16 * i) * 1024; const bf16* bn = gKN + (R0 + 16 * i) * 1024; const bf16* bk = gKD + (R0 + 16 * i) * 1024; const bf16* bv = gV + (R0 + 16 * i) * NP;
            const u32x4 q = *(const u32x4*)(bq + vq), kn = *(const u32x4*)(bn + vq), kd = *(const u32x4*)(bk + vq), v = *(const u32x4*)(bv + vv);
            *(LAS u32x4*)(lq + O_QD + i * 16 * QS) = q; *(LAS u32x4*)(lq + O_KN + i * 16 * QS) = kn;
            *(LAS u32x4*)(lk + O_KD + i * 16 * KS) = kd; *(LAS u32x4*)(lk + O_V + i * 16 * KS) = v;
            if (i == 1) asm volatile("" ::: "memory"); } }
        if (tid < 64) *(LAS f32x4*)(lds + O_DL + tid * 16) = *(const f32x4*)(gDL + (size_t)c * 1024 + tid * 4);
        __syncthreads();
        { const int ib = wv >> 1, jb0 = 2 * (wv & 1); f32x4 at0 = {0.f, 0.f, 0.f, 0.f}, at1 = at0;
#pragma unroll
            for (int ks = 0; ks < 8; ++ks) { const int cb = (32 * ks + 8 * g4) * 2;
                const bf16x8 a = *(const LAS bf16x8*)(lds + O_QD + (16 * ib + i16) * QS + cb);
                const bf16x8 b0 = *(const LAS bf16x8*)(lds + O_KN + (16 * jb0 + i16) * QS + cb), b1 = *(const LAS bf16x8*)(lds + O_KN + (16 * (jb0 + 1) + i16) * QS + cb);
                at0 = MFMA16(a, b0, at0); at1 = MFMA16(a, b1, at1); }
#pragma unroll
            for (int rg = 0; rg < 4; ++rg) { const int i = 16 * ib + 4 * g4 + rg, j0 = 16 * jb0 + i16, j1 = j0 + 16;
                const bool k0 = dir ? (j0 >= i) : (j0 <= i), k1 = dir ? (j1 >= i) : (j1 <= i);
                *(LAS bf16*)(lds + O_ATT + i * AS + j0 * 2) = k0 ? f2bf(at0[rg]) : (bf16)0; *(LAS bf16*)(lds + O_ATT + i * AS + j1 * 2) = k1 ? f2bf(at1[rg]) : (bf16)0; } }
        f32x16 o0 = f32x16{}, o1 = f32x16{};
#pragma unroll
        for (int dkb = 0; dkb < 8; ++dkb)
#pragma unroll
            for (int st = 0; st < 2; ++st) { u32x4 pb; pb.x = pk2(S[dkb][8 * st + 0], S[dkb][8 * st + 1]); pb.y = pk2(S[dkb][8 * st + 2], S[dkb][8 * st + 3]);
                pb.z = pk2(S[dkb][8 * st + 4], S[dkb][8 * st + 5]); pb.w = pk2(S[dkb][8 * st + 6], S[dkb][8 * st + 7]); const bf16x8 bfr = __builtin_bit_cast(bf16x8, pb);
                const int dko = (32 * dkb + 16 * st + 4 * hh) * 2;
                const s16x4 l0 = *(const LAS s16x4*)(lds + O_QD + r32 * QS + dko), h0 = *(const LAS s16x4*)(lds + O_QD + r32 * QS + dko + 16);
                const s16x4 l1 = *(const LAS s16x4*)(lds + O_QD + (32 + r32) * QS + dko), h1 = *(const LAS s16x4*)(lds + O_QD + (32 + r32) * QS + dko + 16);
                o0 = MFMA32(cat8(l0, h0), bfr, o0); o1 = MFMA32(cat8(l1, h1), bfr, o1); }
        __syncthreads();
        bf16x8 Vf[4];
#pragma unroll
        for (int ks = 0; ks < 4; ++ks) { LAS unsigned char* p = lds + O_V + (16 * ks + 8 * hh + (i16 >> 2)) * KS + (32 * wv + 16 * (g4 & 1) + 4 * (i16 & 3)) * 2;
            Vf[ks] = cat8(vtr(p), vtr(p + 4 * KS)); }
#pragma unroll
        for (int ks = 0; ks < 4; ++ks) { const int cb = (16 * ks + 8 * hh) * 2;
            const bf16x8 a0 = *(const LAS bf16x8*)(lds + O_ATT + r32 * AS + cb), a1 = *(const LAS bf16x8*)(lds + O_ATT + (32 + r32) * AS + cb);
            o0 = MFMA32(a0, Vf[ks], o0); o1 = MFMA32(a1, Vf[ks], o1); }
        { bf16* ob = gO + R0 * D; const unsigned lo_ = (unsigned)(4 * hh * D + r32);
#pragma unroll
          for (int rg = 0; rg < 16; ++rg) { const unsigned off = lo_ + (unsigned)(((rg & 3) + 8 * (rg >> 2)) * D);
            ob[off] = f2bf(o0[rg]); ob[off + 32 * D] = f2bf(o1[rg]); } }
#pragma unroll
        for (int dkb = 0; dkb < 8; ++dkb) {
#pragma unroll
            for (int q = 0; q < 4; ++q) { const f32x4 dl = *(const LAS f32x4*)(lds + O_DL + (32 * dkb + 8 * q + 4 * hh) * 4);
                S[dkb][4 * q + 0] *= dl.x; S[dkb][4 * q + 1] *= dl.y; S[dkb][4 * q + 2] *= dl.z; S[dkb][4 * q + 3] *= dl.w; }
#pragma unroll
            for (int ks = 0; ks < 4; ++ks) { LAS unsigned char* p = lds + O_KD + (16 * ks + 8 * hh + (i16 >> 2)) * KS + (32 * dkb + 16 * (g4 & 1) + 4 * (i16 & 3)) * 2;
                S[dkb] = MFMA32(cat8(vtr(p), vtr(p + 4 * KS)), Vf[ks], S[dkb]); } }
        __syncthreads();
    }
}
__device__ __forceinline__ void lru_scan_unit(Frame& F, int unit) {
    refresh(F);
    LAS f32x4* SEG = (LAS f32x4*)F.lds;
    const int b = unit >> 5, d = (unit >> 4) & 1, g = unit & 15, cp = F.lane, seg = F.wave, ch = 128 * g + 2 * cp;
    const bf16* la = ((bf16*)(F.ws + WS_LA)) + (size_t)d * M * D + ch; const bf16* bx = ((bf16*)(F.ws + WS_LA)) + (size_t)(2 + d) * M * D + ch; bf16* hs = ((bf16*)(F.ws + WS_HS)) + (size_t)d * M * D + ch;
    const int p0 = 288 * seg;
#define LRU_ROW(p) ((size_t)b * TT + (d == 0 ? ((p) < LC ? TL + (p) : (p) - LC) : ((p) < LC ? TL + LC - 1 - (p) : TL - 1 - ((p) - LC))))
    float h0 = 0.f, h1 = 0.f, A0 = 1.f, A1 = 1.f;
#pragma unroll 8
    for (int i = 0; i < 288; ++i) { const size_t row = LRU_ROW(p0 + i); const unsigned lv = *(const unsigned*)(la + row * D), bv = *(const unsigned*)(bx + row * D);
        const float a0 = __expf(bflo(lv)), a1 = __expf(bfhi(lv)); h0 = a0 * h0 + bflo(bv); h1 = a1 * h1 + bfhi(bv); A0 *= a0; A1 *= a1; }
    __syncthreads();
    SEG[seg * 64 + cp] = (f32x4){A0, h0, A1, h1};
    __syncthreads();
    h0 = 0.f; h1 = 0.f;
    for (int s2 = 0; s2 < seg; ++s2) { const f32x4 v = SEG[s2 * 64 + cp]; h0 = v.x * h0 + v.y; h1 = v.z * h1 + v.w; }
#pragma unroll 8
    for (int i = 0; i < 288; ++i) { const size_t row = LRU_ROW(p0 + i); const unsigned lv = *(const unsigned*)(la + row * D), bv = *(const unsigned*)(bx + row * D);
        const float a0 = __expf(bflo(lv)), a1 = __expf(bfhi(lv)); h0 = a0 * h0 + bflo(bv); h1 = a1 * h1 + bfhi(bv); *(unsigned*)(hs + row * D) = pk2(h0, h1); }
#undef LRU_ROW
    __syncthreads();
}
__device__ __forceinline__ void attn_unit_latent(Frame& F, int idx) {
    const int qb = idx & 7, g = (idx >> 3) & 3, kvh = (idx >> 5) & 3, b = idx >> 7, h = kvh * 4 + g;
    const size_t r0 = (size_t)b * TT + 256 * qb, k0 = (size_t)b * TT;
    att::attn_dense_body(((bf16*)(F.ws + WS_PROJ)) + r0 * NP + C_AQ + h * 128, ((bf16*)(F.ws + WS_PROJ)) + k0 * NP + C_AK + kvh * 128, ((bf16*)(F.ws + WS_PROJ)) + k0 * NP + C_AV + kvh * 128, ((bf16*)(F.ws + WS_OBR)) + (size_t)M * D + r0 * D + h * 128, TT, (char*)F.lds);
    __syncthreads();
}
__device__ __forceinline__ void attn_unit_ctx(Frame& F, int idx) {
    const int h = idx & 15, b = idx >> 4, kvh = h >> 2; const size_t r0 = (size_t)b * TT + TL;
    att::attn_dense_body(((bf16*)(F.ws + WS_PROJ)) + r0 * NP + C_AQ + h * 128, ((bf16*)(F.ws + WS_PROJ)) + r0 * NP + C_AK + kvh * 128, ((bf16*)(F.ws + WS_PROJ)) + r0 * NP + C_AV + kvh * 128, ((bf16*)(F.ws + WS_OBR)) + (size_t)M * D + r0 * D + h * 128, LC, (char*)F.lds);
    __syncthreads();
}
__device__ __forceinline__ void phase_mix(Frame& F) {
    const int w = F.vcu;
    if (w < 64) { if constexpr (EN(6)) gla_unit(F, w); return; }
    const int w2 = w - 64, NA = F.G - 64;
    if constexpr (EN(7)) for (int idx = w2; idx < 512; idx += NA) attn_unit_latent(F, idx);
    for (int it = NA - 1 - w2; it < 192; it += NA) { if (it < 64) { if constexpr (EN(7)) attn_unit_ctx(F, it); } else { if constexpr (EN(8)) lru_scan_unit(F, it - 64); } }
}

__device__ __forceinline__ void phase_post(Frame& F, int l) {
    refresh(F);
    const int gw = F.vcu * NWAVES + F.wave, NGW = F.G * NWAVES, lane = F.lane;
    f32x4 gn0 = *(const f32x4*)(F.ka->in[I_GNG] + l * 512 + 8 * lane), gn1 = *(const f32x4*)(F.ka->in[I_GNG] + l * 512 + 8 * lane + 4);
    for (int row = gw; row < M; row += NGW) {
#pragma unroll
        for (int hd = 0; hd < 4; ++hd) { const int col = hd * 512 + 8 * lane;
            const u32x4 a = *(const u32x4*)(((bf16*)(F.ws + WS_OF)) + (size_t)row * D + col), bb = *(const u32x4*)(((bf16*)(F.ws + WS_OB)) + (size_t)row * D + col), rr = *(const u32x4*)(((bf16*)(F.ws + WS_PROJ)) + (size_t)row * NP + C_GR + col);
            float o[8] = {bflo(a.x) + bflo(bb.x), bfhi(a.x) + bfhi(bb.x), bflo(a.y) + bflo(bb.y), bfhi(a.y) + bfhi(bb.y), bflo(a.z) + bflo(bb.z), bfhi(a.z) + bfhi(bb.z), bflo(a.w) + bflo(bb.w), bfhi(a.w) + bfhi(bb.w)};
            const float r[8] = {bflo(rr.x), bfhi(rr.x), bflo(rr.y), bfhi(rr.y), bflo(rr.z), bfhi(rr.z), bflo(rr.w), bfhi(rr.w)};
            float ss = 0.f;
#pragma unroll
            for (int e = 0; e < 8; ++e) ss += o[e] * o[e];
            const float rstd = 1.0f / sqrtf(wave_sum(ss) * (1.0f / 512.0f) + EPS);
            const float gn[8] = {gn0.x, gn0.y, gn0.z, gn0.w, gn1.x, gn1.y, gn1.z, gn1.w};
#pragma unroll
            for (int e = 0; e < 8; ++e) o[e] = o[e] * rstd * gn[e] * siluf_(r[e]);
            u32x4 w; w.x = pk2(o[0], o[1]); w.y = pk2(o[2], o[3]); w.z = pk2(o[4], o[5]); w.w = pk2(o[6], o[7]);
            *(u32x4*)(((bf16*)(F.ws + WS_OBR)) + (size_t)row * D + col) = w; }
#pragma unroll
        for (int j = 0; j < 4; ++j) { const int col = j * 512 + 8 * lane;
            const u32x4 a = *(const u32x4*)(((bf16*)(F.ws + WS_HS)) + (size_t)row * D + col), bb = *(const u32x4*)(((bf16*)(F.ws + WS_HS)) + ((size_t)M + row) * D + col), yy = *(const u32x4*)(((bf16*)(F.ws + WS_PROJ)) + (size_t)row * NP + C_LY + col);
            float o[8] = {bflo(a.x) + bflo(bb.x), bfhi(a.x) + bfhi(bb.x), bflo(a.y) + bflo(bb.y), bfhi(a.y) + bfhi(bb.y), bflo(a.z) + bflo(bb.z), bfhi(a.z) + bfhi(bb.z), bflo(a.w) + bflo(bb.w), bfhi(a.w) + bfhi(bb.w)};
            const float y[8] = {bflo(yy.x), bfhi(yy.x), bflo(yy.y), bfhi(yy.y), bflo(yy.z), bfhi(yy.z), bflo(yy.w), bfhi(yy.w)};
#pragma unroll
            for (int e = 0; e < 8; ++e) o[e] *= gelu_tanh(y[e]);
            u32x4 w; w.x = pk2(o[0], o[1]); w.y = pk2(o[2], o[3]); w.z = pk2(o[4], o[5]); w.w = pk2(o[6], o[7]);
            *(u32x4*)(((bf16*)(F.ws + WS_OBR)) + ((size_t)2 * M + row) * D + col) = w; }
    }
}
}

using namespace mk;
constexpr int N_PHASES = 42;
typedef KArgs Args;

__global__ void __launch_bounds__(NTHR, 2) hybrid_fwd(Args args) {
    extern __shared__ __attribute__((aligned(16))) unsigned char lds_raw[];
    Frame F;
    F.lds = (LAS unsigned char*)lds_raw;
    F.tid = threadIdx.x; F.lane = F.tid & 63; F.wave = __builtin_amdgcn_readfirstlane(F.tid >> 6);
    F.G = gridDim.x; { const int bx = blockIdx.x; F.vcu = (F.G % 8 == 0) ? (bx % 8) * (F.G / 8) + bx / 8 : bx; }
    F.ka = &args; F.ws = args.ws;
    unsigned char* ws = args.ws;
    volatile LAS unsigned* MISC = (volatile LAS unsigned*)(F.lds + MISC_OFF);
    if (F.tid < 64) MISC[F.tid] = 0u;
    __syncthreads();
    const int lo = args.ph_lo, hi = args.ph_hi;
    XcdBarrier bar; bar.bar = (unsigned*)(ws + WS_CTL) + CW_BAR; bar.x = 0; bar.st = nullptr;
    if (hi - lo > 1) bar = xcd_barrier_post((unsigned*)(ws + WS_CTL) + CW_BAR, MISC + 8);
#define IN(k) (lo <= (k) && (k) < hi)
#define SEAM(k) do { if (hi > (k) + 1) xcd_barrier(bar); } while (0)
    const int c_id = (int)blockIdx.x;

    if (IN(0)) { if constexpr (EN(0)) phase_prologue(F); SEAM(0); }
    for (int l = 0; l < DEPTH; ++l) {
        const int pb = 1 + 10 * l;
        const float* modl = ((float*)(F.ws + WS_MOD)) + (size_t)l * 5 * (6 * D);
        if (IN(pb + 0)) { if constexpr (EN(1)) phase_norm(F, l, F.ka->in[I_NMIX] + (size_t)l * D, 0, 1); SEAM(pb + 0); }
        if (IN(pb + 1)) {
            pg8::Gemm g{((bf16*)(F.ws + WS_U)), (const bf16*)(ws + WS_WIN + l * WIN_L), M, NINP, D}; pg8::StaticOrder S; S.init(M, NINP, F.G, c_id);
            pg8::EpiProj E{((bf16*)(F.ws + WS_PROJ)), ((float*)(F.ws + WS_DEC))};
            if constexpr (EN(2)) pg8::gemm_phase<pg8::EpiProj, pg8::StaticOrder, true, true>(F.lds, g, S, E);
            SEAM(pb + 1); }
        if (IN(pb + 2)) { if constexpr (EN(3)) prep_attn(F, l); if constexpr (EN(4)) prep_gla(F, l); __syncthreads(); if constexpr (EN(5)) prep_lru(F, l); SEAM(pb + 2); }
        if (IN(pb + 3)) { phase_mix(F); SEAM(pb + 3); }
        if (IN(pb + 4)) { if constexpr (EN(9)) phase_post(F, l); SEAM(pb + 4); }
        if (IN(pb + 5)) {
            pg8::Gemm g{((bf16*)(F.ws + WS_OBR)), (const bf16*)(ws + WS_WBR + l * WBR_L), 3 * M, 3 * D, D}; pg8::BranchOrder S; S.init(F.G, c_id);
            pg8::EpiBranch E{((bf16*)(F.ws + WS_PROJ)), F.ka->in[I_BMERGE] + (size_t)l * 3 * D, ((float*)(F.ws + WS_MF)), ((bf16*)(F.ws + WS_MG))};
            if constexpr (EN(10)) pg8::gemm_phase<pg8::EpiBranch, pg8::BranchOrder, true, true>(F.lds, g, S, E);
            SEAM(pb + 5); }
        if (IN(pb + 6)) {
            pg8::Gemm g{((bf16*)(F.ws + WS_MG)), (const bf16*)(ws + WS_WOUT + l * WOUT_L), M, D, D}; pg8::StaticOrder S; S.init(M, D, F.G, c_id);
            pg8::EpiRes E{((float*)(F.ws + WS_H)), modl + 2 * D};
            if constexpr (EN(11)) pg8::gemm_phase<pg8::EpiRes, pg8::StaticOrder, true, true>(F.lds, g, S, E);
            SEAM(pb + 6); }
        if (IN(pb + 7)) { phase_norm(F, l, F.ka->in[I_NFFN] + (size_t)l * D, 3, 4); SEAM(pb + 7); }
        if (IN(pb + 8)) {
            pg8::Gemm g{((bf16*)(F.ws + WS_U)), (const bf16*)(ws + WS_WF1 + l * WF1_L), M, NF1, D}; pg8::StaticOrder S; S.init(M, NF1, F.G, c_id);
            pg8::EpiSwiglu E{((bf16*)(F.ws + WS_ACT))};
            if constexpr (EN(12)) pg8::gemm_phase<pg8::EpiSwiglu, pg8::StaticOrder, true, true>(F.lds, g, S, E);
            SEAM(pb + 8); }
        if (IN(pb + 9)) {
            pg8::Gemm g{((bf16*)(F.ws + WS_ACT)), (const bf16*)(ws + WS_WF2 + l * WF2_L), M, D, FF}; pg8::StaticOrder S; S.init(M, D, F.G, c_id);
            pg8::EpiRes E{((float*)(F.ws + WS_H)), modl + 5 * D};
            if constexpr (EN(13)) pg8::gemm_phase<pg8::EpiRes, pg8::StaticOrder, true, true>(F.lds, g, S, E);
            SEAM(pb + 9); }
    }
    if (IN(41)) { if constexpr (EN(14)) phase_final(F); }
#undef IN
#undef SEAM
}

#ifndef MK_LAUNCH_PER_PHASE
#define MK_LAUNCH_PER_PHASE 0
#endif
extern "C" void kernel_launch(void* const* d_in, const int* in_sizes, int n_in, void* d_out, int out_size, void* d_ws, size_t ws_size, hipStream_t stream) {
    static int grid = 0;
    if (grid == 0) {
        if (n_in != N_INPUTS || out_size != NB * TL * D || ws_size < WS_END) { fprintf(stderr, "kernel_launch: shape mismatch n_in %d out %d ws %zu (need %zu)\n", n_in, out_size, ws_size, (size_t)WS_END); grid = -1; return; }
        int dev = 0, cus = 0, per_cu = 0;
        if (hipGetDevice(&dev) != hipSuccess || hipDeviceGetAttribute(&cus, hipDeviceAttributeMultiprocessorCount, dev) != hipSuccess) { grid = -1; return; }
        if (hipFuncSetAttribute((const void*)hybrid_fwd, hipFuncAttributeMaxDynamicSharedMemorySize, LDS_BYTES) != hipSuccess) { fprintf(stderr, "kernel_launch: hipFuncSetAttribute failed\n"); grid = -1; return; }
        if (hipOccupancyMaxActiveBlocksPerMultiprocessor(&per_cu, (const void*)hybrid_fwd, NTHR, LDS_BYTES) != hipSuccess || per_cu < 1) fprintf(stderr, "kernel_launch: occupancy query says %d\n", per_cu);
        (void)hipGetLastError();
        grid = cus;
        if (grid != 256) fprintf(stderr, "kernel_launch: %d CUs (built for 256)\n", grid);
    }
    if (grid < 0) return;
    (void)hipMemsetAsync((char*)d_ws + WS_CTL, 0, CTL_ZERO_BYTES, stream);
    Args a{};
    for (int i = 0; i < N_INPUTS; ++i) a.in[i] = (const float*)d_in[i];
    a.out = (float*)d_out; a.ws = (unsigned char*)d_ws;
#if MK_LAUNCH_PER_PHASE
    for (int p = 0; p < N_PHASES; ++p) { a.ph_lo = p; a.ph_hi = p + 1; hipLaunchKernelGGL(hybrid_fwd, dim3(grid), dim3(NTHR), LDS_BYTES, stream, a); }
#else
    a.ph_lo = 0; a.ph_hi = N_PHASES; hipLaunchKernelGGL(hybrid_fwd, dim3(grid), dim3(NTHR), LDS_BYTES, stream, a);
#endif
    const hipError_t le = hipPeekAtLastError();
    if (le != hipSuccess) fprintf(stderr, "kernel_launch: launch failed: %s\n", hipGetErrorName(le));
}
```

Before: 10.90 ms.

## Keep branch accumulators across GEMM units, defer residual add, and retune scans

The branch GEMM epilogue now keeps accumulators in registers across the three branch units instead of round-tripping an fp32 merge buffer. It folds the sigmoid gates into a ratio so the sum accumulates inside the MMA accumulators. Residual GEMMs write a bf16 gated delta that the next norm phase adds into H, removing fp32 read-modify-write in the epilogues but adding bf16 rounding of the residual update. GLA prep drops the KD buffer and the first decay pass, the LRU scan is vectorised to 8 channels per thread, and the mix phase rebalances LRU and context-attention work. REP_MASK repetition hooks are added for profiling.

```diff
diff --git a/kernel.hip b/kernel.hip
--- a/kernel.hip
+++ b/kernel.hip
@@ -126,6 +126,7 @@
         if constexpr (ALIGN_EPI) { if (wr == 0) PG8_BAR; }
         if constexpr (!Epi::AFTER_DRAIN) { E(acc, cur, wr, wc, fr, fq); S.done(cur); }
         if (!has_next) break;
+        if (!E.keep(cur)) {
 #pragma unroll
         for (int a = 0; a < 2; ++a)
 #pragma unroll
@@ -134,6 +135,7 @@
                 for (int m = 0; m < 4; ++m)
 #pragma unroll
                     for (int n = 0; n < 2; ++n) acc[a][b][m][n] = (f32x4){0.f, 0.f, 0.f, 0.f};
+        }
         cur = nxt; cA = nA; cB = nB; ++ui;
         if constexpr (ALIGN_EPI) { if (wr == 1) PG8_BAR; }
     }
@@ -224,6 +226,10 @@
 #define PH_MASK 0xFFFFFFFFu
 #endif
 #define EN(k) (((PH_MASK) >> (k)) & 1u)
+#ifndef REP_MASK
+#define REP_MASK 0u
+#endif
+#define RP(k) (((REP_MASK) >> (k)) & 1u)
 namespace mk {
 typedef unsigned short bf16;
 typedef short bf16x8 __attribute__((ext_vector_type(8)));
@@ -257,7 +263,7 @@
 constexpr size_t WS_LA = 1346 * MiB, ACT36 = 36 * MiB;
 constexpr size_t WS_HS = 1490 * MiB;
 constexpr size_t WS_OBR = 1562 * MiB;
-constexpr size_t WS_MF = 1670 * MiB, WS_MG = 1742 * MiB, WS_ACT = 1778 * MiB, WS_END = 1877 * MiB;
+constexpr size_t WS_MF = 1670 * MiB, WS_Y = WS_MF, WS_MG = 1742 * MiB, WS_ACT = 1778 * MiB, WS_END = 1877 * MiB;
 static_assert((size_t)NINP * D * 2 == WIN_L && (size_t)M * NP * 2 == 342 * MiB && (size_t)M * D * 4 == 72 * MiB && (size_t)M * FF * 2 == 99 * MiB, "ws map");
 constexpr int CW_BAR = 4096;
 
@@ -299,6 +305,7 @@
 struct EpiProj {
     static constexpr bool PERM = true, AFTER_DRAIN = false;
     bf16_t* P; float* DEC;
+    __device__ __forceinline__ bool keep(const Unit&) const { return false; }
     __device__ __forceinline__ void operator()(const f32x4 (&acc)[2][2][4][2], const Unit& u, int wr, int wc, int fr, int fq) const {
         const int row0 = u.pm * BM + wr * 64 + fr;
         if (u.pn < 76) {
@@ -322,60 +329,67 @@
 };
 struct EpiBranch {
     static constexpr bool PERM = true, AFTER_DRAIN = false;
-    const bf16_t* P; const float* bmerge; float* MF; bf16_t* MG;
-    __device__ __forceinline__ void operator()(const f32x4 (&acc)[2][2][4][2], const Unit& u, int wr, int wc, int fr, int fq) const {
-        const int n = u.pn >> 3, pn = u.pn & 7, pm = u.pm - 36 * n;
-        const int row0 = pm * BM + wr * 64 + fr, col0 = pn * BM + wc * 32 + 8 * fq;
-        f32x4 bm[2][2];
-#pragma unroll
-        for (int bj = 0; bj < 2; ++bj)
-#pragma unroll
-            for (int q = 0; q < 2; ++q) bm[bj][q] = *(const f32x4*)(bmerge + n * 2048 + col0 + bj * HALF + 4 * q);
+    const bf16_t* P; const float* bmerge; bf16_t* MG;
+    __device__ __forceinline__ bool keep(const Unit& u) const { return (u.pn >> 3) < 2; }
+    static __device__ __forceinline__ void unpack8(const u32x4 g, const f32x4 b0, const f32x4 b1, float (&x)[8]) {
+        x[0] = __uint_as_float(g.x << 16) + b0[0]; x[1] = __uint_as_float(g.x & 0xffff0000u) + b0[1]; x[2] = __uint_as_float(g.y << 16) + b0[2]; x[3] = __uint_as_float(g.y & 0xffff0000u) + b0[3];
+        x[4] = __uint_as_float(g.z << 16) + b1[0]; x[5] = __uint_as_float(g.z & 0xffff0000u) + b1[1]; x[6] = __uint_as_float(g.w << 16) + b1[2]; x[7] = __uint_as_float(g.w & 0xffff0000u) + b1[3]; }
+    __device__ __forceinline__ void operator()(f32x4 (&acc)[2][2][4][2], const Unit& u, int wr, int wc, int fr, int fq) const {
+        const int n = u.pn >> 3, pn = u.pn & 7, pm = u.pm - 36 * n, n1 = n < 2 ? n + 1 : 2;
+        const int col0 = pn * BM + wc * 32 + 8 * fq;
+        const bf16_t* ga = P + (size_t)pm * BM * mk::NP + mk::C_GATE + n * 2048; const bf16_t* gb = P + (size_t)pm * BM * mk::NP + mk::C_GATE + n1 * 2048;
+        const float* ba = bmerge + n * 2048; const float* bb = bmerge + n1 * 2048;
+        const unsigned goff = (unsigned)((wr * 64 + fr) * mk::NP + col0);
 #pragma unroll
         for (int ai = 0; ai < 2; ++ai)
 #pragma unroll
-            for (int m = 0; m < 4; ++m) { const size_t row = (size_t)(row0 + ai * HALF + m * 16);
-#pragma unroll
-                for (int bj = 0; bj < 2; ++bj) { const int col = col0 + bj * HALF;
-                    const u32x4 gl = *(const u32x4*)(P + row * mk::NP + mk::C_GATE + n * 2048 + col);
-                    f32x4 g0, g1;
-                    g0[0] = __uint_as_float(gl.x << 16); g0[1] = __uint_as_float(gl.x & 0xffff0000u); g0[2] = __uint_as_float(gl.y << 16); g0[3] = __uint_as_float(gl.y & 0xffff0000u);
-                    g1[0] = __uint_as_float(gl.z << 16); g1[1] = __uint_as_float(gl.z & 0xffff0000u); g1[2] = __uint_as_float(gl.w << 16); g1[3] = __uint_as_float(gl.w & 0xffff0000u);
-                    f32x4 v0, v1;
-#pragma unroll
-                    for (int e = 0; e < 4; ++e) { v0[e] = acc[ai][bj][m][0][e] * ep_sigmoid(g0[e] + bm[bj][0][e]); v1[e] = acc[ai][bj][m][1][e] * ep_sigmoid(g1[e] + bm[bj][1][e]); }
-                    float* mf = MF + row * 2048 + col;
-                    if (n == 0) { *(f32x4*)mf = v0; *(f32x4*)(mf + 4) = v1; }
-                    else if (n == 1) { *(f32x4*)mf = *(const f32x4*)mf + v0; *(f32x4*)(mf + 4) = *(const f32x4*)(mf + 4) + v1; }
-                    else { v0 = *(const f32x4*)mf + v0; v1 = *(const f32x4*)(mf + 4) + v1;
+            for (int m = 0; m < 4; ++m) { const unsigned go = goff + (unsigned)((ai * HALF + m * 16) * mk::NP);
+#pragma unroll
+                for (int bj = 0; bj < 2; ++bj) { float xa[8], xb[8];
+                    unpack8(*(const u32x4*)(ga + go + bj * HALF), *(const f32x4*)(ba + col0 + bj * HALF), *(const f32x4*)(ba + col0 + bj * HALF + 4), xa);
+                    unpack8(*(const u32x4*)(gb + go + bj * HALF), *(const f32x4*)(bb + col0 + bj * HALF), *(const f32x4*)(bb + col0 + bj * HALF + 4), xb);
+#pragma unroll
+                    for (int e = 0; e < 8; ++e) { const float num = n < 2 ? 1.0f + __expf(-xb[e]) : 1.0f; xa[e] = num * __builtin_amdgcn_rcpf(1.0f + __expf(-xa[e])); }
+#pragma unroll
+                    for (int e = 0; e < 4; ++e) { acc[ai][bj][m][0][e] *= xa[e]; acc[ai][bj][m][1][e] *= xa[4 + e]; } }
+                if (m & 1) asm volatile("" ::: "memory"); }
+        if (n == 2) { bf16_t* ob = MG + (size_t)pm * BM * 2048; const unsigned ooff = (unsigned)((wr * 64 + fr) * 2048 + col0);
+#pragma unroll
+            for (int ai = 0; ai < 2; ++ai)
+#pragma unroll
+                for (int m = 0; m < 4; ++m) { const unsigned oo = ooff + (unsigned)((ai * HALF + m * 16) * 2048);
+#pragma unroll
+                    for (int bj = 0; bj < 2; ++bj) { const f32x4 v0 = acc[ai][bj][m][0], v1 = acc[ai][bj][m][1];
                         u32x4 w; w.x = cvt_pk_bf16(v0[0], v0[1]); w.y = cvt_pk_bf16(v0[2], v0[3]); w.z = cvt_pk_bf16(v1[0], v1[1]); w.w = cvt_pk_bf16(v1[2], v1[3]);
-                        *(u32x4*)(MG + row * 2048 + col) = w; } } }
+                        *(u32x4*)(ob + oo + bj * HALF) = w; } } }
     }
 };
 struct EpiRes {
-    static constexpr bool PERM = false, AFTER_DRAIN = false;
-    float* H; const float* gate;
+    static constexpr bool PERM = true, AFTER_DRAIN = false;
+    bf16_t* Y; const float* gate;
+    __device__ __forceinline__ bool keep(const Unit&) const { return false; }
     __device__ __forceinline__ void operator()(const f32x4 (&acc)[2][2][4][2], const Unit& u, int wr, int wc, int fr, int fq) const {
         const int b = u.pm / 9, rt = (u.pm - 9 * b) < 8 ? b : 4;
-        const int row0 = u.pm * BM + wr * 64 + fr, col0 = u.pn * BM + wc * 32 + 4 * fq;
+        const int row0 = u.pm * BM + wr * 64 + fr, col0 = u.pn * BM + wc * 32 + 8 * fq;
         f32x4 gv[2][2];
 #pragma unroll
         for (int bj = 0; bj < 2; ++bj)
 #pragma unroll
-            for (int n = 0; n < 2; ++n) gv[bj][n] = *(const f32x4*)(gate + rt * 12288 + col0 + bj * HALF + n * 16);
+            for (int q = 0; q < 2; ++q) gv[bj][q] = *(const f32x4*)(gate + rt * 12288 + col0 + bj * HALF + 4 * q);
 #pragma unroll
         for (int ai = 0; ai < 2; ++ai)
 #pragma unroll
-            for (int m = 0; m < 4; ++m) { float* hp = H + (size_t)(row0 + ai * HALF + m * 16) * 2048 + col0;
-#pragma unroll
-                for (int bj = 0; bj < 2; ++bj)
-#pragma unroll
-                    for (int n = 0; n < 2; ++n) { float* p = hp + bj * HALF + n * 16; *(f32x4*)p = *(const f32x4*)p + gv[bj][n] * acc[ai][bj][m][n]; } }
+            for (int m = 0; m < 4; ++m) { bf16_t* yp = Y + (size_t)(row0 + ai * HALF + m * 16) * 2048 + col0;
+#pragma unroll
+                for (int bj = 0; bj < 2; ++bj) { const f32x4 v0 = acc[ai][bj][m][0] * gv[bj][0], v1 = acc[ai][bj][m][1] * gv[bj][1];
+                    u32x4 w; w.x = cvt_pk_bf16(v0[0], v0[1]); w.y = cvt_pk_bf16(v0[2], v0[3]); w.z = cvt_pk_bf16(v1[0], v1[1]); w.w = cvt_pk_bf16(v1[2], v1[3]);
+                    *(u32x4*)(yp + bj * HALF) = w; } }
     }
 };
 struct EpiSwiglu {
     static constexpr bool PERM = true, AFTER_DRAIN = false;
     bf16_t* ACT;
+    __device__ __forceinline__ bool keep(const Unit&) const { return false; }
     __device__ __forceinline__ void operator()(const f32x4 (&acc)[2][2][4][2], const Unit& u, int wr, int wc, int fr, int fq) const {
         const int row0 = u.pm * BM + wr * 64 + fr, col0 = u.pn * HALF + wc * 32 + 8 * fq;
 #pragma unroll
@@ -615,13 +629,18 @@
     }
 }
 
-__device__ __forceinline__ void phase_norm(Frame& F, int l, const float* gain, int i_shift, int i_scale) {
+__device__ __forceinline__ void phase_norm(Frame& F, int l, const float* gain, int i_shift, int i_scale, bool has_y) {
     refresh(F);
     const int gw = F.vcu * NWAVES + F.wave, NGW = F.G * NWAVES, lane = F.lane;
     for (int row = gw; row < M; row += NGW) { const int b = row / TT, t = row - b * TT, rt = t < TL ? b : 4;
-        const f32x4* hp = (const f32x4*)(((float*)(F.ws + WS_H)) + (size_t)row * D); f32x4 v[8]; float ss = 0.f;
-#pragma unroll
-        for (int j = 0; j < 8; ++j) { v[j] = hp[lane + 64 * j]; ss += (v[j].x * v[j].x + v[j].y * v[j].y) + (v[j].z * v[j].z + v[j].w * v[j].w); }
+        f32x4* hp = (f32x4*)(((float*)(F.ws + WS_H)) + (size_t)row * D); f32x4 v[8]; float ss = 0.f;
+#pragma unroll
+        for (int j = 0; j < 8; ++j) v[j] = hp[lane + 64 * j];
+        if (has_y) { const u32x2* yp = (const u32x2*)(((bf16*)(F.ws + WS_Y)) + (size_t)row * D);
+#pragma unroll
+            for (int j = 0; j < 8; ++j) { const u32x2 y = yp[lane + 64 * j]; v[j].x += bflo(y.x); v[j].y += bfhi(y.x); v[j].z += bflo(y.y); v[j].w += bfhi(y.y); hp[lane + 64 * j] = v[j]; } }
+#pragma unroll
+        for (int j = 0; j < 8; ++j) ss += (v[j].x * v[j].x + v[j].y * v[j].y) + (v[j].z * v[j].z + v[j].w * v[j].w);
         const float rstd = 1.0f / sqrtf(wave_sum(ss) * (1.0f / D) + EPS);
         const float* mod = ((float*)(F.ws + WS_MOD)) + ((size_t)l * 5 + rt) * (6 * D);
         u32x2* up = (u32x2*)(((bf16*)(F.ws + WS_U)) + (size_t)row * D);
@@ -633,9 +652,10 @@
     refresh(F);
     const int gw = F.vcu * NWAVES + F.wave, NGW = F.G * NWAVES, lane = F.lane; const float* gain = F.ka->in[I_FNG];
     for (int idx = gw; idx < NB * TL; idx += NGW) { const int b = idx / TL, t = idx - b * TL; const size_t row = (size_t)b * TT + t;
-        const f32x4* hp = (const f32x4*)(((float*)(F.ws + WS_H)) + row * D); f32x4 v[8]; float ss = 0.f;
-#pragma unroll
-        for (int j = 0; j < 8; ++j) { v[j] = hp[lane + 64 * j]; ss += (v[j].x * v[j].x + v[j].y * v[j].y) + (v[j].z * v[j].z + v[j].w * v[j].w); }
+        const f32x4* hp = (const f32x4*)(((float*)(F.ws + WS_H)) + row * D); const u32x2* yp = (const u32x2*)(((bf16*)(F.ws + WS_Y)) + row * D); f32x4 v[8]; float ss = 0.f;
+#pragma unroll
+        for (int j = 0; j < 8; ++j) { v[j] = hp[lane + 64 * j]; const u32x2 y = yp[lane + 64 * j]; v[j].x += bflo(y.x); v[j].y += bfhi(y.x); v[j].z += bflo(y.y); v[j].w += bfhi(y.y);
+            ss += (v[j].x * v[j].x + v[j].y * v[j].y) + (v[j].z * v[j].z + v[j].w * v[j].w); }
         const float rstd = 1.0f / sqrtf(wave_sum(ss) * (1.0f / D) + EPS);
         f32x4* op = (f32x4*)(F.ka->out + (size_t)idx * D);
 #pragma unroll
@@ -660,7 +680,7 @@
 __device__ __forceinline__ void prep_gla(Frame& F, int l) {
     refresh(F);
     LAS float* DECs = (LAS float*)F.lds;
-    const int tid = F.tid, dir = tid >> 8, cp = tid & 255;
+    const int tid = F.tid, dir = F.wave >> 2, cp = tid & 255;
     for (int u = F.vcu; u < 288; u += F.G) { const int b = u / 72, rem = u - b * 72, c = rem >> 1, half = rem & 1; const size_t R0 = (size_t)b * TT + 64 * c;
         __syncthreads();
         *(LAS f32x4*)(DECs + tid * 4) = *(const f32x4*)(((float*)(F.ws + WS_DEC)) + R0 * 32 + tid * 4);
@@ -670,24 +690,20 @@
 #pragma unroll
         for (int r = 0; r < 16; ++r) wv[r] = *(const f32x2*)(F.ka->in[I_GWD] + (((size_t)l * 2 + dir) * 16 + r) * 1024 + k0);
         const f32x2 bd = *(const f32x2*)(F.ka->in[I_GBD] + ((size_t)l * 2 + dir) * 1024 + k0);
+        const bf16* pq = ((bf16*)(F.ws + WS_PROJ)) + R0 * NP + C_GQ; const bf16* pk = ((bf16*)(F.ws + WS_PROJ)) + R0 * NP + C_GK;
+        bf16* QDp = ((bf16*)(F.ws + WS_QD)) + ((size_t)dir * M + R0) * 1024; bf16* KNp = ((bf16*)(F.ws + WS_QD)) + ((size_t)(2 + dir) * M + R0) * 1024;
         f32x2 run = {0.f, 0.f};
-#define GLA_LA(t_, la_) do { f32x2 z = bd; _Pragma("unroll") for (int r = 0; r < 16; ++r) z += DECs[(t_) * 32 + dir * 16 + r] * wv[r]; \
-            la_.x = (fminf(z.x, 0.f) - __logf(1.0f + __expf(-fabsf(z.x)))) * 0.0625f; la_.y = (fminf(z.y, 0.f) - __logf(1.0f + __expf(-fabsf(z.y)))) * 0.0625f; } while (0)
-#pragma unroll 4
-        for (int i = 0; i < 64; ++i) { const int t = dir ? 63 - i : i; f32x2 la; GLA_LA(t, la); run += la; }
-        const f32x2 tot = run;
-        { f32x2 dl; dl.x = __expf(tot.x); dl.y = __expf(tot.y); *(f32x2*)(((float*)(F.ws + WS_DL)) + ((size_t)dir * 144 + b * 36 + c) * 1024 + k0) = dl; }
-        bf16* QDp = ((bf16*)(F.ws + WS_QD)) + (size_t)dir * M * 1024; bf16* KNp = ((bf16*)(F.ws + WS_QD)) + (size_t)(2 + dir) * M * 1024; bf16* KDp = ((bf16*)(F.ws + WS_QD)) + (size_t)(4 + dir) * M * 1024;
-        run = (f32x2){0.f, 0.f};
-#pragma unroll 4
-        for (int i = 0; i < 64; ++i) { const int t = dir ? 63 - i : i; const size_t row = R0 + t; f32x2 la; GLA_LA(t, la); run += la;
-            const unsigned q2 = *(const unsigned*)(((bf16*)(F.ws + WS_PROJ)) + row * NP + C_GQ + k0), k2 = *(const unsigned*)(((bf16*)(F.ws + WS_PROJ)) + row * NP + C_GK + k0);
-            const float e0 = __expf(run.x), e1 = __expf(run.y), n0 = __expf(-run.x), n1 = __expf(-run.y), d0 = __expf(tot.x - run.x), d1 = __expf(tot.y - run.y);
-            const float q0 = bflo(q2) * 0.0625f, q1 = bfhi(q2) * 0.0625f, kk0 = bflo(k2), kk1 = bfhi(k2);
-            *(unsigned*)(QDp + row * 1024 + k0) = pk2(q0 * e0, q1 * e1);
-            *(unsigned*)(KNp + row * 1024 + k0) = pk2(kk0 * n0, kk1 * n1);
-            *(unsigned*)(KDp + row * 1024 + k0) = pk2(kk0 * d0, kk1 * d1); }
-#undef GLA_LA
+#pragma unroll 8
+        for (int i = 0; i < 64; ++i) { const int t = dir ? 63 - i : i; f32x2 z = bd;
+#pragma unroll
+            for (int r4 = 0; r4 < 4; ++r4) { const f32x4 dv = *(const LAS f32x4*)(DECs + t * 32 + dir * 16 + 4 * r4);
+                z += dv.x * wv[4 * r4] + dv.y * wv[4 * r4 + 1] + dv.z * wv[4 * r4 + 2] + dv.w * wv[4 * r4 + 3]; }
+            run.x += (fminf(z.x, 0.f) - __logf(1.0f + __expf(-fabsf(z.x)))) * 0.0625f; run.y += (fminf(z.y, 0.f) - __logf(1.0f + __expf(-fabsf(z.y)))) * 0.0625f;
+            const unsigned q2 = *(const unsigned*)(pq + (unsigned)(t * NP + k0)), k2 = *(const unsigned*)(pk + (unsigned)(t * NP + k0));
+            const float e0 = __expf(run.x), e1 = __expf(run.y), n0 = __expf(-run.x), n1 = __expf(-run.y);
+            *(unsigned*)(QDp + (unsigned)(t * 1024 + k0)) = pk2(bflo(q2) * 0.0625f * e0, bfhi(q2) * 0.0625f * e1);
+            *(unsigned*)(KNp + (unsigned)(t * 1024 + k0)) = pk2(bflo(k2) * n0, bfhi(k2) * n1); }
+        { f32x2 dl; dl.x = __expf(run.x); dl.y = __expf(run.y); *(f32x2*)(((float*)(F.ws + WS_DL)) + ((size_t)dir * 144 + b * 36 + c) * 1024 + k0) = dl; }
     }
 }
 __device__ __forceinline__ void prep_lru(Frame& F, int l) {
@@ -753,27 +769,31 @@
     constexpr int QS = 528, KS = 576, AS = 144;
     constexpr int O_QD = 0, O_KN = 33792, O_KD = 67584, O_V = 104448, O_ATT = 141312, O_DL = 150528;
     LAS unsigned char* lds = F.lds;
-    const int tid = F.tid, lane = F.lane, wv = F.wave, r32 = lane & 31, hh = lane >> 5, i16 = lane & 15, g4 = lane >> 4;
+    const int wv = F.wave;
     const int b = unit >> 4, hd = (unit >> 2) & 3, dir = (unit >> 1) & 1, half = unit & 1;
-    const bf16* gQD = ((bf16*)(F.ws + WS_QD)) + (size_t)dir * M * 1024 + hd * 256; const bf16* gKN = ((bf16*)(F.ws + WS_QD)) + (size_t)(2 + dir) * M * 1024 + hd * 256; const bf16* gKD = ((bf16*)(F.ws + WS_QD)) + (size_t)(4 + dir) * M * 1024 + hd * 256;
+    const bf16* gQD = ((bf16*)(F.ws + WS_QD)) + (size_t)dir * M * 1024 + hd * 256; const bf16* gKN = ((bf16*)(F.ws + WS_QD)) + (size_t)(2 + dir) * M * 1024 + hd * 256;
     const bf16* gV = ((bf16*)(F.ws + WS_PROJ)) + C_GV + hd * 512 + half * 256;
     bf16* gO = (dir ? ((bf16*)(F.ws + WS_OB)) : ((bf16*)(F.ws + WS_OF))) + hd * 512 + half * 256 + 32 * wv;
     const float* gDL = ((float*)(F.ws + WS_DL)) + ((size_t)dir * 144 + b * 36) * 1024 + hd * 256;
     f32x16 S[8];
 #pragma unroll
     for (int i = 0; i < 8; ++i) S[i] = f32x16{};
+    u32x4 pq[4], pn[4], pv[4]; f32x4 pdl;
+#define GLA_CHUNK(s_) (dir ? 35 - (s_) : ((s_) < 4 ? 32 + (s_) : (s_) - 4))
+#define GLA_PREFETCH(s_) do { const int c_ = GLA_CHUNK(s_); const size_t R_ = (size_t)b * TT + 64 * c_; \
+        _Pragma("unroll") for (int i = 0; i < 4; ++i) { pq[i] = *(const u32x4*)(gQD + (R_ + 16 * i) * 1024 + vq); pn[i] = *(const u32x4*)(gKN + (R_ + 16 * i) * 1024 + vq); } } while (0)
+    { const int tid = F.tid; const unsigned vq = (unsigned)((tid >> 5) * 1024 + 8 * (tid & 31)); GLA_PREFETCH(0); }
     for (int s = 0; s < 36; ++s) {
-        const int c = dir ? 35 - s : (s < 4 ? 32 + s : s - 4); const size_t R0 = (size_t)b * TT + 64 * c;
-        { const unsigned vq = (unsigned)((tid >> 5) * 1024 + 8 * (tid & 31)), vv = (unsigned)((tid >> 5) * NP + 8 * (tid & 31));
-          LAS unsigned char* lq = lds + (tid >> 5) * QS + 16 * (tid & 31); LAS unsigned char* lk = lds + (tid >> 5) * KS + 16 * (tid & 31);
-#pragma unroll
-          for (int i = 0; i < 4; ++i) {
-            const bf16* bq = gQD + (R0 + 16 * i) * 1024; const bf16* bn = gKN + (R0 + 16 * i) * 1024; const bf16* bk = gKD + (R0 + 16 * i) * 1024; const bf16* bv = gV + (R0 + 16 * i) * NP;
-            const u32x4 q = *(const u32x4*)(bq + vq), kn = *(const u32x4*)(bn + vq), kd = *(const u32x4*)(bk + vq), v = *(const u32x4*)(bv + vv);
-            *(LAS u32x4*)(lq + O_QD + i * 16 * QS) = q; *(LAS u32x4*)(lq + O_KN + i * 16 * QS) = kn;
-            *(LAS u32x4*)(lk + O_KD + i * 16 * KS) = kd; *(LAS u32x4*)(lk + O_V + i * 16 * KS) = v;
-            if (i == 1) asm volatile("" ::: "memory"); } }
-        if (tid < 64) *(LAS f32x4*)(lds + O_DL + tid * 16) = *(const f32x4*)(gDL + (size_t)c * 1024 + tid * 4);
+        int t_ = F.tid; asm volatile("" : "+v"(t_));
+        const int tid = t_, lane = tid & 63, r32 = lane & 31, hh = lane >> 5, i16 = lane & 15, g4 = lane >> 4;
+        const unsigned vq = (unsigned)((tid >> 5) * 1024 + 8 * (tid & 31)), vv = (unsigned)((tid >> 5) * NP + 8 * (tid & 31));
+        LAS unsigned char* lq = lds + (tid >> 5) * QS + 16 * (tid & 31); LAS unsigned char* lk = lds + (tid >> 5) * KS + 16 * (tid & 31);
+        const int c = GLA_CHUNK(s); const size_t R0 = (size_t)b * TT + 64 * c;
+#pragma unroll
+        for (int i = 0; i < 4; ++i) { *(LAS u32x4*)(lq + O_QD + i * 16 * QS) = pq[i]; *(LAS u32x4*)(lq + O_KN + i * 16 * QS) = pn[i]; *(LAS u32x4*)(lk + O_KD + i * 16 * KS) = pn[i]; }
+#pragma unroll
+        for (int i = 0; i < 4; ++i) pv[i] = *(const u32x4*)(gV + (R0 + 16 * i) * NP + vv);
+        pdl = *(const f32x4*)(gDL + (size_t)c * 1024 + (tid & 63) * 4);
         __syncthreads();
         { const int ib = wv >> 1, jb0 = 2 * (wv & 1); f32x4 at0 = {0.f, 0.f, 0.f, 0.f}, at1 = at0;
 #pragma unroll
@@ -795,6 +815,9 @@
                 const s16x4 l0 = *(const LAS s16x4*)(lds + O_QD + r32 * QS + dko), h0 = *(const LAS s16x4*)(lds + O_QD + r32 * QS + dko + 16);
                 const s16x4 l1 = *(const LAS s16x4*)(lds + O_QD + (32 + r32) * QS + dko), h1 = *(const LAS s16x4*)(lds + O_QD + (32 + r32) * QS + dko + 16);
                 o0 = MFMA32(cat8(l0, h0), bfr, o0); o1 = MFMA32(cat8(l1, h1), bfr, o1); }
+#pragma unroll
+        for (int i = 0; i < 4; ++i) *(LAS u32x4*)(lk + O_V + i * 16 * KS) = pv[i];
+        if (tid < 64) *(LAS f32x4*)(lds + O_DL + tid * 16) = pdl;
         __syncthreads();
         bf16x8 Vf[4];
 #pragma unroll
@@ -808,36 +831,54 @@
 #pragma unroll
           for (int rg = 0; rg < 16; ++rg) { const unsigned off = lo_ + (unsigned)(((rg & 3) + 8 * (rg >> 2)) * D);
             ob[off] = f2bf(o0[rg]); ob[off + 32 * D] = f2bf(o1[rg]); } }
+        if (s + 1 < 36) GLA_PREFETCH(s + 1);
 #pragma unroll
         for (int dkb = 0; dkb < 8; ++dkb) {
 #pragma unroll
+            for (int ks = 0; ks < 4; ++ks) { LAS unsigned char* p = lds + O_KD + (16 * ks + 8 * hh + (i16 >> 2)) * KS + (32 * dkb + 16 * (g4 & 1) + 4 * (i16 & 3)) * 2;
+                S[dkb] = MFMA32(cat8(vtr(p), vtr(p + 4 * KS)), Vf[ks], S[dkb]); }
+#pragma unroll
             for (int q = 0; q < 4; ++q) { const f32x4 dl = *(const LAS f32x4*)(lds + O_DL + (32 * dkb + 8 * q + 4 * hh) * 4);
-                S[dkb][4 * q + 0] *= dl.x; S[dkb][4 * q + 1] *= dl.y; S[dkb][4 * q + 2] *= dl.z; S[dkb][4 * q + 3] *= dl.w; }
-#pragma unroll
-            for (int ks = 0; ks < 4; ++ks) { LAS unsigned char* p = lds + O_KD + (16 * ks + 8 * hh + (i16 >> 2)) * KS + (32 * dkb + 16 * (g4 & 1) + 4 * (i16 & 3)) * 2;
-                S[dkb] = MFMA32(cat8(vtr(p), vtr(p + 4 * KS)), Vf[ks], S[dkb]); } }
+                S[dkb][4 * q + 0] *= dl.x; S[dkb][4 * q + 1] *= dl.y; S[dkb][4 * q + 2] *= dl.z; S[dkb][4 * q + 3] *= dl.w; } }
         __syncthreads();
     }
+#undef GLA_CHUNK
+#undef GLA_PREFETCH
 }
 __device__ __forceinline__ void lru_scan_unit(Frame& F, int unit) {
     refresh(F);
-    LAS f32x4* SEG = (LAS f32x4*)F.lds;
-    const int b = unit >> 5, d = (unit >> 4) & 1, g = unit & 15, cp = F.lane, seg = F.wave, ch = 128 * g + 2 * cp;
+    LAS float* SEG = (LAS float*)F.lds;
+    const int b = unit >> 5, d = (unit >> 4) & 1, g = unit & 15, cg = F.lane & 15, seg = F.wave * 4 + (F.lane >> 4), ch = 128 * g + 8 * cg;
     const bf16* la = ((bf16*)(F.ws + WS_LA)) + (size_t)d * M * D + ch; const bf16* bx = ((bf16*)(F.ws + WS_LA)) + (size_t)(2 + d) * M * D + ch; bf16* hs = ((bf16*)(F.ws + WS_HS)) + (size_t)d * M * D + ch;
-    const int p0 = 288 * seg;
+    const int p0 = 72 * seg;
 #define LRU_ROW(p) ((size_t)b * TT + (d == 0 ? ((p) < LC ? TL + (p) : (p) - LC) : ((p) < LC ? TL + LC - 1 - (p) : TL - 1 - ((p) - LC))))
-    float h0 = 0.f, h1 = 0.f, A0 = 1.f, A1 = 1.f;
+    float h[8], A[8];
+#pragma unroll
+    for (int e = 0; e < 8; ++e) { h[e] = 0.f; A[e] = 1.f; }
 #pragma unroll 8
-    for (int i = 0; i < 288; ++i) { const size_t row = LRU_ROW(p0 + i); const unsigned lv = *(const unsigned*)(la + row * D), bv = *(const unsigned*)(bx + row * D);
-        const float a0 = __expf(bflo(lv)), a1 = __expf(bfhi(lv)); h0 = a0 * h0 + bflo(bv); h1 = a1 * h1 + bfhi(bv); A0 *= a0; A1 *= a1; }
+    for (int i = 0; i < 72; ++i) { const size_t row = LRU_ROW(p0 + i); const u32x4 lv = *(const u32x4*)(la + row * D), bv = *(const u32x4*)(bx + row * D);
+        const unsigned lw[4] = {lv.x, lv.y, lv.z, lv.w}, bw[4] = {bv.x, bv.y, bv.z, bv.w};
+#pragma unroll
+        for (int e = 0; e < 4; ++e) { const float a0 = __expf(bflo(lw[e])), a1 = __expf(bfhi(lw[e]));
+            h[2 * e] = a0 * h[2 * e] + bflo(bw[e]); h[2 * e + 1] = a1 * h[2 * e + 1] + bfhi(bw[e]); A[2 * e] *= a0; A[2 * e + 1] *= a1; } }
     __syncthreads();
-    SEG[seg * 64 + cp] = (f32x4){A0, h0, A1, h1};
+    { LAS float* sp = SEG + (seg * 16 + cg) * 16;
+      *(LAS f32x4*)(sp) = (f32x4){A[0], A[1], A[2], A[3]}; *(LAS f32x4*)(sp + 4) = (f32x4){A[4], A[5], A[6], A[7]};
+      *(LAS f32x4*)(sp + 8) = (f32x4){h[0], h[1], h[2], h[3]}; *(LAS f32x4*)(sp + 12) = (f32x4){h[4], h[5], h[6], h[7]}; }
     __syncthreads();
-    h0 = 0.f; h1 = 0.f;
-    for (int s2 = 0; s2 < seg; ++s2) { const f32x4 v = SEG[s2 * 64 + cp]; h0 = v.x * h0 + v.y; h1 = v.z * h1 + v.w; }
+#pragma unroll
+    for (int e = 0; e < 8; ++e) h[e] = 0.f;
+    for (int s2 = 0; s2 < seg; ++s2) { const LAS float* sp = SEG + (s2 * 16 + cg) * 16;
+        const f32x4 a0 = *(const LAS f32x4*)(sp), a1 = *(const LAS f32x4*)(sp + 4), h0 = *(const LAS f32x4*)(sp + 8), h1 = *(const LAS f32x4*)(sp + 12);
+        h[0] = a0.x * h[0] + h0.x; h[1] = a0.y * h[1] + h0.y; h[2] = a0.z * h[2] + h0.z; h[3] = a0.w * h[3] + h0.w;
+        h[4] = a1.x * h[4] + h1.x; h[5] = a1.y * h[5] + h1.y; h[6] = a1.z * h[6] + h1.z; h[7] = a1.w * h[7] + h1.w; }
 #pragma unroll 8
-    for (int i = 0; i < 288; ++i) { const size_t row = LRU_ROW(p0 + i); const unsigned lv = *(const unsigned*)(la + row * D), bv = *(const unsigned*)(bx + row * D);
-        const float a0 = __expf(bflo(lv)), a1 = __expf(bfhi(lv)); h0 = a0 * h0 + bflo(bv); h1 = a1 * h1 + bfhi(bv); *(unsigned*)(hs + row * D) = pk2(h0, h1); }
+    for (int i = 0; i < 72; ++i) { const size_t row = LRU_ROW(p0 + i); const u32x4 lv = *(const u32x4*)(la + row * D), bv = *(const u32x4*)(bx + row * D);
+        const unsigned lw[4] = {lv.x, lv.y, lv.z, lv.w}, bw[4] = {bv.x, bv.y, bv.z, bv.w}; unsigned ow[4];
+#pragma unroll
+        for (int e = 0; e < 4; ++e) { const float a0 = __expf(bflo(lw[e])), a1 = __expf(bfhi(lw[e]));
+            h[2 * e] = a0 * h[2 * e] + bflo(bw[e]); h[2 * e + 1] = a1 * h[2 * e + 1] + bfhi(bw[e]); ow[e] = pk2(h[2 * e], h[2 * e + 1]); }
+        *(u32x4*)(hs + row * D) = (u32x4){ow[0], ow[1], ow[2], ow[3]}; }
 #undef LRU_ROW
     __syncthreads();
 }
@@ -854,10 +895,13 @@
 }
 __device__ __forceinline__ void phase_mix(Frame& F) {
     const int w = F.vcu;
-    if (w < 64) { if constexpr (EN(6)) gla_unit(F, w); return; }
+    if (w < 64) { if constexpr (EN(6)) gla_unit(F, w); if constexpr (RP(7)) gla_unit(F, w); return; }
     const int w2 = w - 64, NA = F.G - 64;
     if constexpr (EN(7)) for (int idx = w2; idx < 512; idx += NA) attn_unit_latent(F, idx);
-    for (int it = NA - 1 - w2; it < 192; it += NA) { if (it < 64) { if constexpr (EN(7)) attn_unit_ctx(F, it); } else { if constexpr (EN(8)) lru_scan_unit(F, it - 64); } }
+    if constexpr (RP(8)) for (int idx = w2; idx < 512; idx += NA) attn_unit_latent(F, idx);
+    { const int nshort = 3 * NA - 512, j = w2 - (NA - nshort);
+      if (nshort > 0 && j >= 0) { for (int it = j; it < 128; it += nshort) lru_scan_unit(F, it); for (int it = j; it < 64; it += nshort) attn_unit_ctx(F, it); }
+      else if (nshort <= 0) { for (int it = w2; it < 128; it += NA) lru_scan_unit(F, it); for (int it = w2; it < 64; it += NA) attn_unit_ctx(F, it); } }
 }
 
 __device__ __forceinline__ void phase_post(Frame& F, int l) {
@@ -914,39 +958,44 @@
 #define SEAM(k) do { if (hi > (k) + 1) xcd_barrier(bar); } while (0)
     const int c_id = (int)blockIdx.x;
 
-    if (IN(0)) { if constexpr (EN(0)) phase_prologue(F); SEAM(0); }
+    if (IN(0)) { if constexpr (EN(0)) phase_prologue(F); if constexpr (RP(0)) { __syncthreads(); phase_prologue(F); } SEAM(0); }
     for (int l = 0; l < DEPTH; ++l) {
         const int pb = 1 + 10 * l;
         const float* modl = ((float*)(F.ws + WS_MOD)) + (size_t)l * 5 * (6 * D);
-        if (IN(pb + 0)) { if constexpr (EN(1)) phase_norm(F, l, F.ka->in[I_NMIX] + (size_t)l * D, 0, 1); SEAM(pb + 0); }
+        if (IN(pb + 0)) { if constexpr (EN(1)) phase_norm(F, l, F.ka->in[I_NMIX] + (size_t)l * D, 0, 1, l > 0); if constexpr (RP(1)) phase_norm(F, l, F.ka->in[I_NMIX] + (size_t)l * D, 0, 1, l > 0); SEAM(pb + 0); }
         if (IN(pb + 1)) {
             pg8::Gemm g{((bf16*)(F.ws + WS_U)), (const bf16*)(ws + WS_WIN + l * WIN_L), M, NINP, D}; pg8::StaticOrder S; S.init(M, NINP, F.G, c_id);
             pg8::EpiProj E{((bf16*)(F.ws + WS_PROJ)), ((float*)(F.ws + WS_DEC))};
             if constexpr (EN(2)) pg8::gemm_phase<pg8::EpiProj, pg8::StaticOrder, true, true>(F.lds, g, S, E);
+            if constexpr (RP(2)) pg8::gemm_phase<pg8::EpiProj, pg8::StaticOrder, true, true>(F.lds, g, S, E);
             SEAM(pb + 1); }
-        if (IN(pb + 2)) { if constexpr (EN(3)) prep_attn(F, l); if constexpr (EN(4)) prep_gla(F, l); __syncthreads(); if constexpr (EN(5)) prep_lru(F, l); SEAM(pb + 2); }
-        if (IN(pb + 3)) { phase_mix(F); SEAM(pb + 3); }
-        if (IN(pb + 4)) { if constexpr (EN(9)) phase_post(F, l); SEAM(pb + 4); }
+        if (IN(pb + 2)) { if constexpr (EN(3)) prep_attn(F, l); if constexpr (EN(4)) prep_gla(F, l); if constexpr (RP(4)) { __syncthreads(); prep_gla(F, l); } __syncthreads(); if constexpr (EN(5)) prep_lru(F, l); if constexpr (RP(5)) { __syncthreads(); prep_lru(F, l); } SEAM(pb + 2); }
+        if (IN(pb + 3)) { phase_mix(F); if constexpr (RP(6)) { __syncthreads(); phase_mix(F); } SEAM(pb + 3); }
+        if (IN(pb + 4)) { if constexpr (EN(9)) phase_post(F, l); if constexpr (RP(9)) phase_post(F, l); SEAM(pb + 4); }
         if (IN(pb + 5)) {
             pg8::Gemm g{((bf16*)(F.ws + WS_OBR)), (const bf16*)(ws + WS_WBR + l * WBR_L), 3 * M, 3 * D, D}; pg8::BranchOrder S; S.init(F.G, c_id);
-            pg8::EpiBranch E{((bf16*)(F.ws + WS_PROJ)), F.ka->in[I_BMERGE] + (size_t)l * 3 * D, ((float*)(F.ws + WS_MF)), ((bf16*)(F.ws + WS_MG))};
+            pg8::EpiBranch E{((bf16*)(F.ws + WS_PROJ)), F.ka->in[I_BMERGE] + (size_t)l * 3 * D, ((bf16*)(F.ws + WS_MG))};
             if constexpr (EN(10)) pg8::gemm_phase<pg8::EpiBranch, pg8::BranchOrder, true, true>(F.lds, g, S, E);
+            if constexpr (RP(10)) pg8::gemm_phase<pg8::EpiBranch, pg8::BranchOrder, true, true>(F.lds, g, S, E);
             SEAM(pb + 5); }
         if (IN(pb + 6)) {
             pg8::Gemm g{((bf16*)(F.ws + WS_MG)), (const bf16*)(ws + WS_WOUT + l * WOUT_L), M, D, D}; pg8::StaticOrder S; S.init(M, D, F.G, c_id);
-            pg8::EpiRes E{((float*)(F.ws + WS_H)), modl + 2 * D};
+            pg8::EpiRes E{((bf16*)(F.ws + WS_Y)), modl + 2 * D};
             if constexpr (EN(11)) pg8::gemm_phase<pg8::EpiRes, pg8::StaticOrder, true, true>(F.lds, g, S, E);
+            if constexpr (RP(11)) { pg8::EpiRes E2{((bf16*)(F.ws + WS_Y)), modl + 2 * D}; pg8::gemm_phase<pg8::EpiRes, pg8::StaticOrder, true, true>(F.lds, g, S, E2); }
             SEAM(pb + 6); }
-        if (IN(pb + 7)) { phase_norm(F, l, F.ka->in[I_NFFN] + (size_t)l * D, 3, 4); SEAM(pb + 7); }
+        if (IN(pb + 7)) { phase_norm(F, l, F.ka->in[I_NFFN] + (size_t)l * D, 3, 4, true); SEAM(pb + 7); }
         if (IN(pb + 8)) {
             pg8::Gemm g{((bf16*)(F.ws + WS_U)), (const bf16*)(ws + WS_WF1 + l * WF1_L), M, NF1, D}; pg8::StaticOrder S; S.init(M, NF1, F.G, c_id);
             pg8::EpiSwiglu E{((bf16*)(F.ws + WS_ACT))};
             if constexpr (EN(12)) pg8::gemm_phase<pg8::EpiSwiglu, pg8::StaticOrder, true, true>(F.lds, g, S, E);
+            if constexpr (RP(12)) pg8::gemm_phase<pg8::EpiSwiglu, pg8::StaticOrder, true, true>(F.lds, g, S, E);
             SEAM(pb + 8); }
         if (IN(pb + 9)) {
             pg8::Gemm g{((bf16*)(F.ws + WS_ACT)), (const bf16*)(ws + WS_WF2 + l * WF2_L), M, D, FF}; pg8::StaticOrder S; S.init(M, D, F.G, c_id);
-            pg8::EpiRes E{((float*)(F.ws + WS_H)), modl + 5 * D};
+            pg8::EpiRes E{((bf16*)(F.ws + WS_Y)), modl + 5 * D};
             if constexpr (EN(13)) pg8::gemm_phase<pg8::EpiRes, pg8::StaticOrder, true, true>(F.lds, g, S, E);
+            if constexpr (RP(13)) { pg8::EpiRes E2{((bf16*)(F.ws + WS_Y)), modl + 5 * D}; pg8::gemm_phase<pg8::EpiRes, pg8::StaticOrder, true, true>(F.lds, g, S, E2); }
             SEAM(pb + 9); }
     }
     if (IN(41)) { if constexpr (EN(14)) phase_final(F); }
```

Result: faster. 10.15 ms (-6.9%).
